# Kernel tuning notes

Hardware: AMD Instinct MI355X
Metric: run time of the kernel (lower is better)

The kernel has to match this reference:

```python
"""One inference step (DEPTH = 2 trunk layers) of a hybrid causal decoder for two request groups sharing the same weights.

Layer 0 (even): ONE combined input projection whose columns feed two parallel head groups:
  A = Conformer convolution module (GLU -> causal depthwise conv width 31 -> channel layernorm -> swish),
  B = native sparse attention (compressed blocks / gathered top-k selected blocks / sliding window, own K/V per branch, sigmoid gates, NoPE).
  Each branch output is multiplied by SiLU of its own gate path; outputs are concatenated into ONE output projection.
Layer 1 (odd): multi-scale causal pooling mixer C (windows 2,4,8,16 on four channel groups, cumulative-sum form, minus the token),
  per-group linear map, per-channel scale, SiLU gate path, output projection.
Every layer: x <- LayerNorm(alpha * x + sublayer(x)), alpha = (2*DEPTH)**0.25 (DeepNorm post-norm).

Inputs:
  x_prompt (BATCH, SEQ, D_MODEL); x_sample (DEC_BATCH, DEC_SEQ, D_MODEL)
  cache_kv_cmp, cache_kv_sel (N_EVEN, N_PHYS_PAGES, PAGE_SIZE, 2, KV_HEADS, HEAD_DIM): paged raw K/V rows
  state_win_kv (N_EVEN, DEC_BATCH, min(WINDOW, PAST_LEN), 2, KV_HEADS, HEAD_DIM)
  state_conv (N_EVEN, DEC_BATCH, CONV_WIDTH - 1, W_CONV)
  state_pool (N_ODD, DEC_BATCH, POOL_MAX - 1, W_POOL)
  page_table (DEC_BATCH, PAST_LEN // PAGE_SIZE) int32
Output tuple:
  y_prompt (BATCH, SEQ, D_MODEL), y_sample (DEC_BATCH, DEC_SEQ, D_MODEL),
  new_kv_cmp_prompt (N_EVEN, BATCH, SEQ, 2, KV_HEADS, HEAD_DIM), new_kv_sel_prompt (same),
  new_win_prompt (N_EVEN, BATCH, min(WINDOW, SEQ), 2, KV_HEADS, HEAD_DIM),
  new_conv_prompt (N_EVEN, BATCH, CONV_WIDTH - 1, W_CONV), new_pool_prompt (N_ODD, BATCH, POOL_MAX - 1, W_POOL),
  new_kv_cmp_sample (N_EVEN, DEC_BATCH, DEC_SEQ, 2, KV_HEADS, HEAD_DIM), new_kv_sel_sample (same),
  new_win_sample (N_EVEN, DEC_BATCH, min(WINDOW, PAST_LEN + DEC_SEQ), 2, KV_HEADS, HEAD_DIM),
  new_conv_sample (N_EVEN, DEC_BATCH, CONV_WIDTH - 1, W_CONV), new_pool_sample (N_ODD, DEC_BATCH, POOL_MAX - 1, W_POOL)
"""
import jax, jax.numpy as jnp
from jax import lax
import numpy as np

D_MODEL = 1024
BATCH = 4
SEQ = 8192
DEPTH = 2
DEC_BATCH = 32
DEC_SEQ = 4
PAST_LEN = 16384
PAGE_SIZE = 128

N_EVEN = (DEPTH + 1) // 2
N_ODD = DEPTH // 2
W_CONV = D_MODEL // 2
CONV_WIDTH = 31
N_HEADS = 8
HEAD_DIM = 64
KV_HEADS = 2
GROUP = N_HEADS // KV_HEADS
W_ATTN = N_HEADS * HEAD_DIM
KV_W = 2 * KV_HEADS * HEAD_DIM
CMP_STRIDE = 16
CMP_BLOCK = 2 * CMP_STRIDE
SEL_BLOCK = 64
N_SEL = 16
WINDOW = 512
Q_BLOCK = 128
W_POOL = D_MODEL
POOL_WINDOWS = (2, 4, 8, 16)
N_POOL_GROUPS = 4
POOL_GROUP_W = W_POOL // N_POOL_GROUPS
POOL_MAX = 16
LN_EPS = 1e-5
NEG_INF = -1e30
SEL_FORCE = 1e9
DEEPNORM_ALPHA = (2 * DEPTH) ** 0.25
DEEPNORM_BETA = (8 * DEPTH) ** -0.25
EVEN_SPLITS = (W_CONV, W_CONV, W_CONV, W_ATTN, KV_W, KV_W, KV_W, 3 * N_HEADS, W_ATTN)
E_IN = 3 * W_CONV + 2 * W_ATTN + 3 * KV_W + 3 * N_HEADS


def layer_norm(x, g, b):
    xf = x.astype(jnp.float32)
    mu = xf.mean(-1, keepdims=True)
    var = jnp.square(xf - mu).mean(-1, keepdims=True)
    y = (xf - mu) * lax.rsqrt(var + LN_EPS) * g.astype(jnp.float32) + b.astype(jnp.float32)
    return y.astype(x.dtype)


def masked_softmax(s, mask):
    s = jnp.where(mask, s.astype(jnp.float32), NEG_INF)
    return jax.nn.softmax(s, axis=-1) * mask


def even_project(x, w_in):
    B, T, _ = x.shape
    h = jnp.einsum('btd,de->bte', x, w_in)
    offsets = np.cumsum(EVEN_SPLITS)[:-1].tolist()
    a_val, a_glu, a_gate, q, kv_c, kv_s, kv_w, g, b_gate = jnp.split(h, offsets, axis=-1)
    kv_shape = (B, T, 2, KV_HEADS, HEAD_DIM)
    u = a_val * jax.nn.sigmoid(a_glu)
    return (u, a_gate, q.reshape(B, T, N_HEADS, HEAD_DIM), kv_c.reshape(kv_shape),
            kv_s.reshape(kv_shape), kv_w.reshape(kv_shape), g.reshape(B, T, N_HEADS, 3), b_gate)


def conv_branch(u_ext, a_gate, conv_w, conv_b, ln_g, ln_b):
    y = lax.conv_general_dilated(u_ext, conv_w[:, None, :], (1,), 'VALID',
                                 dimension_numbers=('NWC', 'WIO', 'NWC'),
                                 feature_group_count=W_CONV) + conv_b
    return jax.nn.silu(layer_norm(y, ln_g, ln_b)) * jax.nn.silu(a_gate)


def compress_kv(kv, w_cmp):
    B, L = kv.shape[:2]
    n_ch = L // CMP_STRIDE
    ch = kv[:, :n_ch * CMP_STRIDE].reshape(B, n_ch, CMP_STRIDE, 2, KV_HEADS, HEAD_DIM)
    kc = (jnp.einsum('bnjchd,jchd->bnchd', ch[:, :-1], w_cmp[:CMP_STRIDE])
          + jnp.einsum('bnjchd,jchd->bnchd', ch[:, 1:], w_cmp[CMP_STRIDE:]))
    kc_end = jnp.arange(n_ch - 1) * CMP_STRIDE + (CMP_BLOCK - 1)
    return kc[:, :, 0], kc[:, :, 1], kc_end


def select_blocks(kv):
    B, L = kv.shape[:2]
    ns = -(-L // SEL_BLOCK)
    kv = jnp.pad(kv, ((0, 0), (0, ns * SEL_BLOCK - L), (0, 0), (0, 0), (0, 0)))
    kv = kv.reshape(B, ns, SEL_BLOCK, 2, KV_HEADS, HEAD_DIM).transpose(3, 0, 4, 1, 2, 5)
    return kv[0], kv[1]


def nsa_block(q, g, q_pos, kc, vc, kc_end, ks, vs, kw, vw, kw_pos):
    B, Q = q.shape[:2]
    qg = q.reshape(B, Q, KV_HEADS, GROUP, HEAD_DIM) * (HEAD_DIM ** -0.5)
    s_c = jnp.einsum('bqhgd,bnhd->bhgqn', qg, kc)
    p_c = masked_softmax(s_c, kc_end[None, :] <= q_pos[:, None])
    o_c = jnp.einsum('bhgqn,bnhd->bqhgd', p_c.astype(vc.dtype), vc)
    ns, nc = ks.shape[2], kc.shape[1]
    per = SEL_BLOCK // CMP_STRIDE
    p_grp = jnp.pad(p_c.sum(2), ((0, 0), (0, 0), (0, 0), (0, per * ns - nc)))
    score = p_grp.reshape(B, KV_HEADS, Q, ns, per)[..., :per - 1].sum(-1)
    blk = jnp.arange(ns)[None, :]
    cur = (q_pos // SEL_BLOCK)[:, None]
    forced = (blk == 0) | ((blk >= cur - 1) & (blk <= cur))
    score = jnp.where(forced, SEL_FORCE, jnp.where(blk <= cur, score, -SEL_FORCE))
    n_top = min(N_SEL, ns)
    _, idx = lax.top_k(score, n_top)
    bi = jnp.arange(B)[:, None, None, None]
    hi = jnp.arange(KV_HEADS)[None, :, None, None]
    n_keys = n_top * SEL_BLOCK
    k_sel = ks[bi, hi, idx].reshape(B, KV_HEADS, Q, n_keys, HEAD_DIM)
    v_sel = vs[bi, hi, idx].reshape(B, KV_HEADS, Q, n_keys, HEAD_DIM)
    pos_sel = (idx[..., None] * SEL_BLOCK + jnp.arange(SEL_BLOCK)).reshape(B, KV_HEADS, Q, n_keys)
    s_s = jnp.einsum('bqhgd,bhqnd->bhgqn', qg, k_sel)
    p_s = masked_softmax(s_s, (pos_sel <= q_pos[:, None])[:, :, None])
    o_s = jnp.einsum('bhgqn,bhqnd->bqhgd', p_s.astype(v_sel.dtype), v_sel)
    rel = q_pos[:, None] - kw_pos[None, :]
    s_w = jnp.einsum('bqhgd,bwhd->bhgqw', qg, kw)
    p_w = masked_softmax(s_w, (rel >= 0) & (rel < WINDOW) & (kw_pos[None, :] >= 0))
    o_w = jnp.einsum('bhgqw,bwhd->bqhgd', p_w.astype(vw.dtype), vw)
    gq = jax.nn.sigmoid(g.reshape(B, Q, KV_HEADS, GROUP, 3).astype(jnp.float32)).astype(q.dtype)
    o = gq[..., 0:1] * o_c + gq[..., 1:2] * o_s + gq[..., 2:3] * o_w
    return o.reshape(B, Q, W_ATTN)


def mixer_out(a_out, b_out, b_gate, w_out):
    h = jnp.concatenate([a_out, b_out * jax.nn.silu(b_gate)], axis=-1)
    return jnp.einsum('bte,ed->btd', h, w_out)


def even_prompt(x, w_in, w_cmp, conv_w, conv_b, ln_g, ln_b, w_out):
    B, T, _ = x.shape
    u, a_gate, q, kv_c, kv_s, kv_w, g, b_gate = even_project(x, w_in)
    u_ext = jnp.pad(u, ((0, 0), (CONV_WIDTH - 1, 0), (0, 0)))
    a_out = conv_branch(u_ext, a_gate, conv_w, conv_b, ln_g, ln_b)
    kc, vc, kc_end = compress_kv(kv_c, w_cmp)
    ks, vs = select_blocks(kv_s)
    kw_pad = jnp.pad(kv_w, ((0, 0), (WINDOW, 0), (0, 0), (0, 0), (0, 0)))
    n_qb = T // Q_BLOCK
    q_b = jnp.swapaxes(q.reshape(B, n_qb, Q_BLOCK, N_HEADS, HEAD_DIM), 0, 1)
    g_b = jnp.swapaxes(g.reshape(B, n_qb, Q_BLOCK, N_HEADS, 3), 0, 1)

    def query_block(args):
        i, q_i, g_i = args
        start = i * Q_BLOCK
        kw_i = lax.dynamic_slice_in_dim(kw_pad, start, WINDOW + Q_BLOCK, axis=1)
        q_pos = start + jnp.arange(Q_BLOCK)
        kw_pos = start - WINDOW + jnp.arange(WINDOW + Q_BLOCK)
        return nsa_block(q_i, g_i, q_pos, kc, vc, kc_end, ks, vs, kw_i[:, :, 0], kw_i[:, :, 1], kw_pos)

    b_out = lax.map(query_block, (jnp.arange(n_qb), q_b, g_b))
    b_out = jnp.swapaxes(b_out, 0, 1).reshape(B, T, W_ATTN)
    y = mixer_out(a_out, b_out, b_gate, w_out)
    return y, kv_c, kv_s, kv_w[:, -min(WINDOW, T):], u_ext[:, -(CONV_WIDTH - 1):]


def even_sample(x, cache_c, cache_s, win_buf, conv_buf, page_table, w_in, w_cmp, conv_w, conv_b, ln_g, ln_b, w_out):
    B, T, _ = x.shape
    past_len = page_table.shape[1] * cache_c.shape[1]
    u, a_gate, q, kv_c, kv_s, kv_w, g, b_gate = even_project(x, w_in)
    u_ext = jnp.concatenate([conv_buf.astype(u.dtype), u], axis=1)
    a_out = conv_branch(u_ext, a_gate, conv_w, conv_b, ln_g, ln_b)

    def paged_rows(cache, new):
        past = cache[page_table].reshape((B, past_len) + cache.shape[2:])
        return jnp.concatenate([past.astype(new.dtype), new], axis=1)

    kc, vc, kc_end = compress_kv(paged_rows(cache_c, kv_c), w_cmp)
    ks, vs = select_blocks(paged_rows(cache_s, kv_s))
    win_ext = jnp.concatenate([win_buf.astype(kv_w.dtype), kv_w], axis=1)
    w_len = win_ext.shape[1]
    q_pos = past_len + jnp.arange(T)
    kw_pos = past_len + T - w_len + jnp.arange(w_len)
    b_out = nsa_block(q, g, q_pos, kc, vc, kc_end, ks, vs, win_ext[:, :, 0], win_ext[:, :, 1], kw_pos)
    y = mixer_out(a_out, b_out, b_gate, w_out)
    return y, kv_c, kv_s, win_ext[:, -min(WINDOW, w_len):], u_ext[:, -(CONV_WIDTH - 1):]


def pool_mixer(x, buf, pos0, w_in, w_grp, scale, w_out):
    B, T, _ = x.shape
    v, gate = jnp.split(jnp.einsum('btd,de->bte', x, w_in), 2, axis=-1)
    P = POOL_MAX - 1
    ext = jnp.concatenate([buf.astype(v.dtype), v], axis=1)
    cs = jnp.pad(jnp.cumsum(ext.astype(jnp.float32), axis=1), ((0, 0), (1, 0), (0, 0)))
    pos = pos0 + jnp.arange(T)
    means = []
    for gi, w in enumerate(POOL_WINDOWS):
        c0, c1 = gi * POOL_GROUP_W, (gi + 1) * POOL_GROUP_W
        win_sum = cs[:, P + 1:P + 1 + T, c0:c1] - cs[:, P + 1 - w:P + 1 - w + T, c0:c1]
        cnt = jnp.minimum(pos + 1, w).astype(jnp.float32)[None, :, None]
        means.append(win_sum / cnt)
    mean = jnp.stack(means, axis=2)
    d = (mean - v.reshape(B, T, N_POOL_GROUPS, POOL_GROUP_W).astype(jnp.float32)).astype(v.dtype)
    mixed = jnp.einsum('btgc,gce->btge', d, w_grp).reshape(B, T, W_POOL) * scale
    y = jnp.einsum('bte,ed->btd', mixed * jax.nn.silu(gate), w_out)
    return y, ext[:, -P:]


def setup_inputs(seed: int = 0) -> dict:
    key = jax.random.key(seed)
    ks = jax.random.split(key, 24)
    n_pages = PAST_LEN // PAGE_SIZE
    n_phys = (DEC_BATCH * n_pages * 5) // 4
    win_buf = min(WINDOW, PAST_LEN)
    nrm = jax.random.normal
    f32 = jnp.float32
    page_table = jax.random.permutation(ks[0], n_phys)[:DEC_BATCH * n_pages].reshape(DEC_BATCH, n_pages).astype(jnp.int32)
    cache_shape = (N_EVEN, n_phys, PAGE_SIZE, 2, KV_HEADS, HEAD_DIM)
    return {
        'x_prompt': nrm(ks[1], (BATCH, SEQ, D_MODEL), f32),
        'x_sample': nrm(ks[2], (DEC_BATCH, DEC_SEQ, D_MODEL), f32),
        'cache_kv_cmp': nrm(ks[3], cache_shape, f32),
        'cache_kv_sel': nrm(ks[4], cache_shape, f32),
        'state_win_kv': nrm(ks[5], (N_EVEN, DEC_BATCH, win_buf, 2, KV_HEADS, HEAD_DIM), f32),
        'state_conv': 0.5 * nrm(ks[6], (N_EVEN, DEC_BATCH, CONV_WIDTH - 1, W_CONV), f32),
        'state_pool': nrm(ks[7], (N_ODD, DEC_BATCH, POOL_MAX - 1, W_POOL), f32),
        'page_table': page_table,
        'w_in_even': nrm(ks[8], (N_EVEN, D_MODEL, E_IN), f32) * D_MODEL ** -0.5,
        'w_cmp': (1.0 + 0.1 * nrm(ks[9], (N_EVEN, CMP_BLOCK, 2, KV_HEADS, HEAD_DIM), f32)) / CMP_BLOCK,
        'conv_w': nrm(ks[10], (N_EVEN, CONV_WIDTH, W_CONV), f32) * CONV_WIDTH ** -0.5,
        'conv_b': 0.02 * nrm(ks[11], (N_EVEN, W_CONV), f32),
        'conv_ln_g': 1.0 + 0.05 * nrm(ks[12], (N_EVEN, W_CONV), f32),
        'conv_ln_b': 0.02 * nrm(ks[13], (N_EVEN, W_CONV), f32),
        'w_out_even': nrm(ks[14], (N_EVEN, W_CONV + W_ATTN, D_MODEL), f32) * (W_CONV + W_ATTN) ** -0.5 * DEEPNORM_BETA,
        'w_in_odd': nrm(ks[15], (N_ODD, D_MODEL, 2 * W_POOL), f32) * D_MODEL ** -0.5,
        'w_pool_grp': nrm(ks[16], (N_ODD, N_POOL_GROUPS, POOL_GROUP_W, POOL_GROUP_W), f32) * POOL_GROUP_W ** -0.5,
        'pool_scale': 1.0 + 0.05 * nrm(ks[17], (N_ODD, W_POOL), f32),
        'w_out_odd': nrm(ks[18], (N_ODD, W_POOL, D_MODEL), f32) * W_POOL ** -0.5 * DEEPNORM_BETA,
        'ln_g': 1.0 + 0.05 * nrm(ks[19], (DEPTH, D_MODEL), f32),
        'ln_b': 0.02 * nrm(ks[20], (DEPTH, D_MODEL), f32),
    }


def reference(x_prompt, x_sample, cache_kv_cmp, cache_kv_sel, state_win_kv, state_conv, state_pool, page_table,
              w_in_even, w_cmp, conv_w, conv_b, conv_ln_g, conv_ln_b, w_out_even,
              w_in_odd, w_pool_grp, pool_scale, w_out_odd, ln_g, ln_b):
    xp, xs = x_prompt, x_sample
    past_len = page_table.shape[1] * cache_kv_cmp.shape[2]
    kvc_p, kvs_p, win_p, conv_p, pool_p = [], [], [], [], []
    kvc_s, kvs_s, win_s, conv_s, pool_s = [], [], [], [], []
    for layer in range(DEPTH):
        j = layer // 2
        if layer % 2 == 0:
            dp, a1, a2, a3, a4 = even_prompt(xp, w_in_even[j], w_cmp[j], conv_w[j], conv_b[j],
                                             conv_ln_g[j], conv_ln_b[j], w_out_even[j])
            ds, b1, b2, b3, b4 = even_sample(xs, cache_kv_cmp[j], cache_kv_sel[j], state_win_kv[j], state_conv[j],
                                             page_table, w_in_even[j], w_cmp[j], conv_w[j], conv_b[j],
                                             conv_ln_g[j], conv_ln_b[j], w_out_even[j])
            kvc_p.append(a1); kvs_p.append(a2); win_p.append(a3); conv_p.append(a4)
            kvc_s.append(b1); kvs_s.append(b2); win_s.append(b3); conv_s.append(b4)
        else:
            buf0 = jnp.zeros((xp.shape[0], POOL_MAX - 1, W_POOL), xp.dtype)
            dp, a5 = pool_mixer(xp, buf0, 0, w_in_odd[j], w_pool_grp[j], pool_scale[j], w_out_odd[j])
            ds, b5 = pool_mixer(xs, state_pool[j], past_len, w_in_odd[j], w_pool_grp[j], pool_scale[j], w_out_odd[j])
            pool_p.append(a5); pool_s.append(b5)
        xp = layer_norm(DEEPNORM_ALPHA * xp + dp, ln_g[layer], ln_b[layer])
        xs = layer_norm(DEEPNORM_ALPHA * xs + ds, ln_g[layer], ln_b[layer])
    return (xp, xs,
            jnp.stack(kvc_p), jnp.stack(kvs_p), jnp.stack(win_p), jnp.stack(conv_p), jnp.stack(pool_p),
            jnp.stack(kvc_s), jnp.stack(kvs_s), jnp.stack(win_s), jnp.stack(conv_s), jnp.stack(pool_s))
```

## Files before the change

kernel.hip:

```cpp
#include <hip/hip_runtime.h>
#include <cstdio>
#include <cstdint>

#ifndef N_LAUNCH_MODE
#define N_LAUNCH_MODE 1
#endif

#define LAS __attribute__((address_space(3)))
#define GAS __attribute__((address_space(1)))
typedef unsigned short bf16_t;
typedef short bf16x8 __attribute__((ext_vector_type(8)));
typedef short s16x4 __attribute__((ext_vector_type(4)));
typedef float f32x4 __attribute__((ext_vector_type(4)));
typedef float f32x2 __attribute__((ext_vector_type(2)));
typedef float f32x16 __attribute__((ext_vector_type(16)));
typedef unsigned u32x4 __attribute__((ext_vector_type(4)));
typedef unsigned u32x2 __attribute__((ext_vector_type(2)));

constexpr int DM = 1024, NBATCH = 4, SEQ = 8192, MP = NBATCH * SEQ, DB = 32, DS = 4, MS = DB * DS, MR = MP + MS, MA = 33024;
constexpr int PAST = 16384, PAGE = 128, NPAGES = PAST / PAGE;
constexpr int WC = 512, WA = 512, KVW = 256, E_IN = 3352, N1 = 3584;
constexpr float LN_EPS = 1e-5f, ALPHA = 1.41421356237309515f;
constexpr float C2 = 0.125f * 1.4426950408889634f;
constexpr float NEGB = -1e30f;
constexpr size_t O_Y = 0, O_YS = 33554432, O_KC = O_YS + 131072, O_KSEL = O_KC + 8388608, O_WIN = O_KSEL + 8388608, O_CONV = O_WIN + 524288,
                 O_POOL = O_CONV + 61440, O_KCS = O_POOL + 61440, O_KSS = O_KCS + 32768, O_WINS = O_KSS + 32768, O_CONVS = O_WINS + 4194304,
                 O_POOLS = O_CONVS + 491520, O_TOTAL = O_POOLS + 491520;
constexpr size_t MiB = 1u << 20;
constexpr size_t WS_CTL = 0, CTL_ZERO_BYTES = 1 * MiB;
constexpr size_t WS_W1T = 2 * MiB, WS_W2T = 9 * MiB, WS_W3T = 11 * MiB, WS_W4T = 15 * MiB, WS_W5T = 16 * MiB, WS_KC = 18 * MiB, WS_SELM = 19 * MiB, WS_SELMS = 20 * MiB,
                 WS_G = 21 * MiB, WS_KCS = 25 * MiB, WS_XA = 48 * MiB, WS_U = 113 * MiB, WS_AG = 146 * MiB, WS_Q = 179 * MiB, WS_BG = 212 * MiB, WS_KS = 245 * MiB,
                 WS_KW = 262 * MiB, WS_OC = 279 * MiB, WS_H2 = 312 * MiB, WS_DP = 377 * MiB, WS_X1 = 507 * MiB, WS_X1A = 636 * MiB, WS_V = 701 * MiB, WS_GT = 766 * MiB,
                 WS_DM = 831 * MiB, WS_MX = 896 * MiB, WS_DP2 = 961 * MiB, WS_END = 1091 * MiB;
constexpr int CW_BAR = 4096;

constexpr int NWAVES = 8, NTHR = 512;
constexpr int LDS_BYTES = 147456, RING_BYTES = 131072, MISC_OFF = RING_BYTES + 320;

struct Prm {
    const float *x_prompt, *x_sample, *cache_c, *cache_s, *state_win, *state_conv, *state_pool;
    const int* page_table;
    const float *w_in_even, *w_cmp, *conv_w, *conv_b, *conv_ln_g, *conv_ln_b, *w_out_even, *w_in_odd, *w_grp, *pool_scale, *w_out_odd, *ln_g, *ln_b;
    float* out; unsigned char* ws;
    int ph_lo, ph_hi;
};

__device__ __forceinline__ unsigned f2bf(float f) { unsigned u = __builtin_bit_cast(unsigned, f); return (u + 0x7fffu + ((u >> 16) & 1u)) >> 16; }
__device__ __forceinline__ unsigned pk2(float lo, float hi) { return f2bf(lo) | (f2bf(hi) << 16); }
__device__ __forceinline__ float bf2f(unsigned short h) { return __builtin_bit_cast(float, (unsigned)h << 16); }
__device__ __forceinline__ float bflo(unsigned w) { return __builtin_bit_cast(float, w << 16); }
__device__ __forceinline__ float bfhi(unsigned w) { return __builtin_bit_cast(float, w & 0xffff0000u); }
__device__ __forceinline__ float sigmoidf_(float x) { return __builtin_amdgcn_rcpf(1.0f + __expf(-x)); }
__device__ __forceinline__ float siluf_(float x) { return x * sigmoidf_(x); }
__device__ __forceinline__ float ex2(float x) { return __builtin_amdgcn_exp2f(x); }
__device__ __forceinline__ float wave_sum(float v) {
#pragma unroll
    for (int o = 1; o < 64; o <<= 1) v += __shfl_xor(v, o);
    return v;
}
__device__ __forceinline__ float wave_max(float v) {
#pragma unroll
    for (int o = 1; o < 64; o <<= 1) v = fmaxf(v, __shfl_xor(v, o));
    return v;
}
__device__ __forceinline__ int crow(int r, int hi) { return (r & 3) + 8 * (r >> 2) + 4 * hi; }
#define LDS_WAIT() asm volatile("s_waitcnt lgkmcnt(0)" ::: "memory")

namespace pg8 {
constexpr int BM = 256, BK = 64, HALF = 128, HTB = HALF * BK * 2, STAGE_BYTES = 8 * HTB, NXCD = 8, WGM = 8;
__host__ __device__ __forceinline__ int lds_byte(int r, int c) { const int st = (r >> 4) * 2 + (c >> 5), rr = r & 15, cc = c & 31, ob = rr * 64 + cc * 2; return st * 1024 + (ob ^ (((ob >> 9) & 1) << 5)); }
__host__ __device__ __forceinline__ void stage_rc(int b, int& R, int& C) { const int st = b / 1024, sb = b % 1024, swz = sb ^ (((sb >> 9) & 1) << 5); R = (st >> 1) * 16 + swz / 64; C = (st & 1) * 32 + (swz % 64) / 2; }
__host__ __device__ __forceinline__ int perm32(int rho) { const int n = rho >> 4, i = rho & 15; return 8 * (i >> 2) + 4 * n + (i & 3); }
struct Unit { int pm, pn; };
struct Gemm { const bf16_t* A; const bf16_t* Bt; int lda, ldb, K, a_pn_off; };
struct StaticOrder {
    int nM, nN, nwg, G, c;
    __host__ __device__ void init(int M, int N, int G_, int c_) { nM = M / BM; nN = N / BM; nwg = nM * nN; G = G_; c = c_; }
    __host__ __device__ bool next(int i, Unit& u) const {
        const long L = (long)i * G + c; if (L >= nwg) return false;
        int wgid = (int)L; { const int q = nwg / NXCD, r = nwg % NXCD, xcd = wgid % NXCD, off = wgid / NXCD; wgid = (xcd < r ? xcd * (q + 1) : r * (q + 1) + (xcd - r) * q) + off; }
        const int nig = WGM * nN, gid = wgid / nig, fm = gid * WGM, gsz = (nM - fm) < WGM ? (nM - fm) : WGM;
        u.pm = fm + ((wgid % nig) % gsz); u.pn = (wgid % nig) / gsz; return true;
    }
};
template <class Epi, class Sched, bool ALIGN_EPI = true>
__device__ __forceinline__ void gemm_phase(LAS unsigned char* lds, const Gemm g, const Sched& S, const Epi& E, const int tid) {
    const int wid = __builtin_amdgcn_readfirstlane(tid >> 6), lane = tid & 63, wr = wid >> 2, wc = wid & 3, fr = lane & 15, fq = lane >> 4;
    const int K = g.K, nt = K / BK;
    unsigned voffA[2], voffB[2];
#pragma unroll
    for (int i = 0; i < 2; ++i) { int R, C; stage_rc(tid * 16 + i * 8192, R, C); const int Rb = Epi::PERM ? ((R & ~31) + perm32(R & 31)) : R;
        voffA[i] = (unsigned)(R * g.lda + C) * 2u; voffB[i] = (unsigned)(Rb * g.ldb + C) * 2u; }
    const size_t kstep = (size_t)(BK * 2);
    const size_t hstepA = (size_t)HALF * g.lda * 2, hstepB = (size_t)HALF * g.ldb * 2;
    const size_t tstepA = 2 * hstepA, tstepB = 2 * hstepB;
    const unsigned ldsw = (unsigned)wid * 1024u;
    const int aoff = lds_byte(wr * 64 + fr, fq * 8), boff = lds_byte(wc * 32 + fr, fq * 8);
#define PG8_SA(b, h) (((b) * 2 + (h)) * HTB)
#define PG8_SB(b, h) ((4 + (b) * 2 + (h)) * HTB)
#define PG8_STAGE(bufoff, gbase, voff) do { _Pragma("unroll") for (int _i = 0; _i < 2; ++_i) \
        __builtin_amdgcn_global_load_lds((const unsigned*)((const char*)(gbase) + (voff)[_i]), (LAS unsigned*)(lds + (bufoff) + ldsw + _i * 8192), 16, 0, 0); } while (0)
#define PG8_LDA(dst, b, h) do { _Pragma("unroll") for (int m = 0; m < 4; ++m) _Pragma("unroll") for (int k = 0; k < 2; ++k) dst[m][k] = *(const LAS bf16x8*)(lds + PG8_SA(b, h) + aoff + m * 2048 + k * 1024); } while (0)
#define PG8_LDB(dst, b, h) do { _Pragma("unroll") for (int n = 0; n < 2; ++n) _Pragma("unroll") for (int k = 0; k < 2; ++k) dst[n][k] = *(const LAS bf16x8*)(lds + PG8_SB(b, h) + boff + n * 2048 + k * 1024); } while (0)
#define PG8_MMA(ai, bj, At, Bt) do { __builtin_amdgcn_s_setprio(1); _Pragma("unroll") for (int m = 0; m < 4; ++m) _Pragma("unroll") for (int n = 0; n < 2; ++n) _Pragma("unroll") for (int k = 0; k < 2; ++k) \
        acc[ai][bj][m][n] = __builtin_amdgcn_mfma_f32_16x16x32_bf16(Bt[n][k], At[m][k], acc[ai][bj][m][n], 0, 0, 0); __builtin_amdgcn_s_setprio(0); } while (0)
#define PG8_WAIT_V(n) asm volatile("s_waitcnt vmcnt(" #n ")" ::: "memory")
#define PG8_WAIT_L(n) asm volatile("s_waitcnt lgkmcnt(" #n ")" ::: "memory")
#define PG8_BAR __builtin_amdgcn_s_barrier()
#define PG8_SCHED __builtin_amdgcn_sched_barrier(0)
    Unit cur, nxt; int ui = 0;
    if (!S.next(0, cur)) return;
    f32x4 acc[2][2][4][2];
#pragma unroll
    for (int a = 0; a < 2; ++a)
#pragma unroll
        for (int b = 0; b < 2; ++b)
#pragma unroll
            for (int m = 0; m < 4; ++m)
#pragma unroll
                for (int n = 0; n < 2; ++n) acc[a][b][m][n] = (f32x4){0.f, 0.f, 0.f, 0.f};
    bf16x8 At[4][2], B0[2][2], B1[2][2];
    const char* cA = (const char*)g.A + (size_t)cur.pm * tstepA + (size_t)cur.pn * g.a_pn_off * 2; const char* cB = (const char*)g.Bt + (size_t)cur.pn * tstepB;
    {
        PG8_STAGE(PG8_SB(0, 0), cB, voffB); PG8_STAGE(PG8_SB(0, 1), cB + hstepB, voffB); PG8_STAGE(PG8_SA(0, 0), cA, voffA); PG8_STAGE(PG8_SA(0, 1), cA + hstepA, voffA);
        if (wr == 1) PG8_BAR;
        PG8_WAIT_V(2); PG8_BAR;
        PG8_STAGE(PG8_SB(1, 0), cB + kstep, voffB); PG8_STAGE(PG8_SA(1, 0), cA + kstep, voffA); PG8_STAGE(PG8_SB(1, 1), cB + hstepB + kstep, voffB);
        PG8_WAIT_V(6); PG8_BAR;
    }
    for (;;) {
        const bool has_next = S.next(ui + 1, nxt);
        const char* nA = has_next ? (const char*)g.A + (size_t)nxt.pm * tstepA + (size_t)nxt.pn * g.a_pn_off * 2 : cA; const char* nB = has_next ? (const char*)g.Bt + (size_t)nxt.pn * tstepB : cB;
        for (int t = 0; t < nt; t += 2) {
            const bool last = (t == nt - 2);
            const char* a1 = cA + (size_t)(t + 1) * kstep;
            const char* a2 = last ? nA : cA + (size_t)(t + 2) * kstep; const char* b2 = last ? nB : cB + (size_t)(t + 2) * kstep;
            const char* a3 = a2 + kstep; const char* b3 = b2 + kstep;
            PG8_LDB(B0, 0, 0); PG8_LDB(B1, 0, 1); PG8_SCHED; PG8_LDA(At, 0, 0); PG8_STAGE(PG8_SA(1, 1), a1 + hstepA, voffA);
            PG8_WAIT_V(8); PG8_WAIT_L(0); PG8_BAR; PG8_MMA(0, 0, At, B0); PG8_MMA(0, 1, At, B1); PG8_BAR; PG8_SCHED;
            PG8_LDA(At, 0, 1); PG8_STAGE(PG8_SB(0, 0), b2, voffB); PG8_STAGE(PG8_SB(0, 1), b2 + hstepB, voffB); PG8_STAGE(PG8_SA(0, 0), a2, voffA);
            PG8_WAIT_V(8); PG8_WAIT_L(0); PG8_BAR; PG8_MMA(1, 0, At, B0); PG8_MMA(1, 1, At, B1); PG8_BAR; PG8_SCHED;
            PG8_LDB(B0, 1, 0); PG8_LDB(B1, 1, 1); PG8_SCHED; PG8_LDA(At, 1, 0); PG8_STAGE(PG8_SA(0, 1), a2 + hstepA, voffA);
            PG8_WAIT_V(8); PG8_WAIT_L(0); PG8_BAR; PG8_MMA(0, 0, At, B0); PG8_MMA(0, 1, At, B1); PG8_BAR; PG8_SCHED;
            PG8_LDA(At, 1, 1); PG8_STAGE(PG8_SB(1, 0), b3, voffB); PG8_STAGE(PG8_SB(1, 1), b3 + hstepB, voffB); PG8_STAGE(PG8_SA(1, 0), a3, voffA);
            PG8_WAIT_V(8); PG8_WAIT_L(0); PG8_BAR; PG8_MMA(1, 0, At, B0); PG8_MMA(1, 1, At, B1); PG8_BAR; PG8_SCHED;
        }
        if constexpr (ALIGN_EPI) { if (wr == 0) PG8_BAR; }
        E(acc, cur, wr, wc, fr, fq);
        if (!has_next) break;
#pragma unroll
        for (int a = 0; a < 2; ++a)
#pragma unroll
            for (int b = 0; b < 2; ++b)
#pragma unroll
                for (int m = 0; m < 4; ++m)
#pragma unroll
                    for (int n = 0; n < 2; ++n) acc[a][b][m][n] = (f32x4){0.f, 0.f, 0.f, 0.f};
        cur = nxt; cA = nA; cB = nB; ++ui;
        if constexpr (ALIGN_EPI) { if (wr == 1) PG8_BAR; }
    }
    PG8_WAIT_V(0);
    if constexpr (!ALIGN_EPI) { if (wr == 0) PG8_BAR; }
    PG8_BAR;
#undef PG8_SA
#undef PG8_SB
#undef PG8_STAGE
#undef PG8_LDA
#undef PG8_LDB
#undef PG8_MMA
#undef PG8_WAIT_V
#undef PG8_WAIT_L
#undef PG8_BAR
#undef PG8_SCHED
}
}

__device__ __forceinline__ void st8bf(bf16_t* p, f32x4 a, f32x4 b) { u32x4 w; w.x = pk2(a[0], a[1]); w.y = pk2(a[2], a[3]); w.z = pk2(b[0], b[1]); w.w = pk2(b[2], b[3]); *(u32x4*)p = w; }
__device__ __forceinline__ f32x4 sig4(f32x4 v) { f32x4 r; r[0] = sigmoidf_(v[0]); r[1] = sigmoidf_(v[1]); r[2] = sigmoidf_(v[2]); r[3] = sigmoidf_(v[3]); return r; }

struct Epi1 {
    static constexpr bool PERM = true;
    bf16_t *U, *AG, *Q, *KS, *KW, *BG; float* G; float* out;
    __device__ __forceinline__ void operator()(const f32x4 (&acc)[2][2][4][2], const pg8::Unit& u, int wr, int wc, int fr, int fq) const {
        const int pn = u.pn, cw = wc * 32 + 8 * fq;
#pragma unroll
        for (int ai = 0; ai < 2; ++ai)
#pragma unroll
            for (int m = 0; m < 4; ++m) {
                const int row = u.pm * 256 + ai * 128 + wr * 64 + m * 16 + fr;
                if (row >= MR) continue;
                const bool smp = row >= MP;
                const int b = smp ? (row - MP) >> 2 : row >> 13, t = smp ? (row - MP) & 3 : row & (SEQ - 1);
                if (pn < 4) {
                    f32x4 v0 = acc[ai][0][m][0] * sig4(acc[ai][1][m][0]), v1 = acc[ai][0][m][1] * sig4(acc[ai][1][m][1]);
                    const int col = pn * 128 + cw;
                    st8bf(U + (size_t)row * 512 + col, v0, v1);
                    float* o = nullptr;
                    if (!smp) { if (t >= SEQ - 30) o = out + O_CONV + ((size_t)b * 30 + (t - (SEQ - 30))) * 512 + col; }
                    else o = out + O_CONVS + ((size_t)b * 30 + 26 + t) * 512 + col;
                    if (o) { *(f32x4*)o = v0; *(f32x4*)(o + 4) = v1; }
                } else if (pn < 6 || pn == 11 || pn == 12) {
                    bf16_t* dst = (pn < 6 ? AG : BG) + (size_t)row * 512 + (pn < 6 ? pn - 4 : pn - 11) * 256 + cw;
#pragma unroll
                    for (int bj = 0; bj < 2; ++bj) { const f32x4 a = acc[ai][bj][m][0], c = acc[ai][bj][m][1]; st8bf(dst + bj * 128, a * sig4(a), c * sig4(c)); }
                } else if (pn < 8) {
                    bf16_t* dst = Q + (size_t)row * 512 + (pn - 6) * 256 + cw;
#pragma unroll
                    for (int bj = 0; bj < 2; ++bj) st8bf(dst + bj * 128, acc[ai][bj][m][0] * C2, acc[ai][bj][m][1] * C2);
                } else if (pn == 8) {
                    float* o = (smp ? out + O_KCS + (size_t)(row - MP) * 256 : out + O_KC + (size_t)row * 256) + cw;
#pragma unroll
                    for (int bj = 0; bj < 2; ++bj) { *(f32x4*)(o + bj * 128) = acc[ai][bj][m][0]; *(f32x4*)(o + bj * 128 + 4) = acc[ai][bj][m][1]; }
                } else if (pn == 9) {
                    float* o = (smp ? out + O_KSS + (size_t)(row - MP) * 256 : out + O_KSEL + (size_t)row * 256) + cw;
                    bf16_t* dst = KS + (size_t)row * 256 + cw;
#pragma unroll
                    for (int bj = 0; bj < 2; ++bj) { *(f32x4*)(o + bj * 128) = acc[ai][bj][m][0]; *(f32x4*)(o + bj * 128 + 4) = acc[ai][bj][m][1]; st8bf(dst + bj * 128, acc[ai][bj][m][0], acc[ai][bj][m][1]); }
                } else if (pn == 10) {
                    float* o = nullptr;
                    if (!smp) { if (t >= SEQ - 512) o = out + O_WIN + ((size_t)b * 512 + (t - (SEQ - 512))) * 256 + cw; }
                    else o = out + O_WINS + ((size_t)b * 512 + 508 + t) * 256 + cw;
                    bf16_t* dst = KW + (size_t)row * 256 + cw;
#pragma unroll
                    for (int bj = 0; bj < 2; ++bj) { st8bf(dst + bj * 128, acc[ai][bj][m][0], acc[ai][bj][m][1]);
                        if (o) { *(f32x4*)(o + bj * 128) = acc[ai][bj][m][0]; *(f32x4*)(o + bj * 128 + 4) = acc[ai][bj][m][1]; } }
                } else {
                    if (wc == 0 && fq < 3) { float* o = G + (size_t)row * 24 + 8 * fq; *(f32x4*)o = sig4(acc[ai][0][m][0]); *(f32x4*)(o + 4) = sig4(acc[ai][0][m][1]); }
                }
            }
    }
};
struct EpiF32 {
    static constexpr bool PERM = false;
    float* O; int ldc;
    __device__ __forceinline__ void operator()(const f32x4 (&acc)[2][2][4][2], const pg8::Unit& u, int wr, int wc, int fr, int fq) const {
#pragma unroll
        for (int ai = 0; ai < 2; ++ai)
#pragma unroll
            for (int m = 0; m < 4; ++m) {
                const int row = u.pm * 256 + ai * 128 + wr * 64 + m * 16 + fr;
                if (row >= MR) continue;
                float* o = O + (size_t)row * ldc + u.pn * 256 + wc * 32 + 4 * fq;
#pragma unroll
                for (int bj = 0; bj < 2; ++bj)
#pragma unroll
                    for (int n = 0; n < 2; ++n) *(f32x4*)(o + bj * 128 + n * 16) = acc[ai][bj][m][n];
            }
    }
};
struct Epi3 {
    static constexpr bool PERM = true;
    bf16_t *V, *GT; float* out;
    __device__ __forceinline__ void operator()(const f32x4 (&acc)[2][2][4][2], const pg8::Unit& u, int wr, int wc, int fr, int fq) const {
        const int pn = u.pn, cw = wc * 32 + 8 * fq;
#pragma unroll
        for (int ai = 0; ai < 2; ++ai)
#pragma unroll
            for (int m = 0; m < 4; ++m) {
                const int row = u.pm * 256 + ai * 128 + wr * 64 + m * 16 + fr;
                if (row >= MR) continue;
                const bool smp = row >= MP;
                const int b = smp ? (row - MP) >> 2 : row >> 13, t = smp ? (row - MP) & 3 : row & (SEQ - 1);
                if (pn < 4) {
                    const int col = pn * 256 + cw;
                    float* o = nullptr;
                    if (!smp) { if (t >= SEQ - 15) o = out + O_POOL + ((size_t)b * 15 + (t - (SEQ - 15))) * 1024 + col; }
                    else o = out + O_POOLS + ((size_t)b * 15 + 11 + t) * 1024 + col;
#pragma unroll
                    for (int bj = 0; bj < 2; ++bj) { st8bf(V + (size_t)row * 1024 + col + bj * 128, acc[ai][bj][m][0], acc[ai][bj][m][1]);
                        if (o) { *(f32x4*)(o + bj * 128) = acc[ai][bj][m][0]; *(f32x4*)(o + bj * 128 + 4) = acc[ai][bj][m][1]; } }
                } else {
                    bf16_t* dst = GT + (size_t)row * 1024 + (pn - 4) * 256 + cw;
#pragma unroll
                    for (int bj = 0; bj < 2; ++bj) { const f32x4 a = acc[ai][bj][m][0], c = acc[ai][bj][m][1]; st8bf(dst + bj * 128, a * sig4(a), c * sig4(c)); }
                }
            }
    }
};
struct Epi4 {
    static constexpr bool PERM = true;
    const bf16_t* GT; const float* scale; bf16_t* MX;
    __device__ __forceinline__ void operator()(const f32x4 (&acc)[2][2][4][2], const pg8::Unit& u, int wr, int wc, int fr, int fq) const {
        const int cw = u.pn * 256 + wc * 32 + 8 * fq;
#pragma unroll
        for (int ai = 0; ai < 2; ++ai)
#pragma unroll
            for (int m = 0; m < 4; ++m) {
                const int row = u.pm * 256 + ai * 128 + wr * 64 + m * 16 + fr;
                if (row >= MR) continue;
#pragma unroll
                for (int bj = 0; bj < 2; ++bj) {
                    const int col = cw + bj * 128;
                    const u32x4 gw = *(const u32x4*)(GT + (size_t)row * 1024 + col);
                    const f32x4 s0 = *(const f32x4*)(scale + col), s1 = *(const f32x4*)(scale + col + 4);
                    f32x4 a = acc[ai][bj][m][0] * s0, c = acc[ai][bj][m][1] * s1;
                    a[0] *= bflo(gw.x); a[1] *= bfhi(gw.x); a[2] *= bflo(gw.y); a[3] *= bfhi(gw.y);
                    c[0] *= bflo(gw.z); c[1] *= bfhi(gw.z); c[2] *= bflo(gw.w); c[3] *= bfhi(gw.w);
                    st8bf(MX + (size_t)row * 1024 + col, a, c);
                }
            }
    }
};
#define XB_TMO      128
#define XB_XCNT(j)  (256  + 64 * (j))
#define XB_XSUB(j)  (1280 + 64 * (j))
#define XB_XGEN(j)  (2304 + 64 * (j))
#define XB_TOP      3328
#define XB_TOPGEN   3392
#define XCD_BAR_WORDS 3456
#define XB_SPIN_CAP (1u << 18)

__device__ __forceinline__ unsigned xb_ld(unsigned* p)              { return __hip_atomic_load(p, __ATOMIC_RELAXED, __HIP_MEMORY_SCOPE_AGENT); }
__device__ __forceinline__ unsigned xb_add(unsigned* p, unsigned v) { return __hip_atomic_fetch_add(p, v, __ATOMIC_RELAXED, __HIP_MEMORY_SCOPE_AGENT); }
__device__ __forceinline__ unsigned xb_xcc_id() { return (unsigned)__builtin_amdgcn_s_getreg((3 << 11) | 20) & 0xFu; }
#define XB_SPIN(cond, bar) do { unsigned _sp = 0; while (cond) { __builtin_amdgcn_s_sleep(1); \
    if ((++_sp & 255u) == 0u) { if (xb_ld(&(bar)[XB_TMO])) break; if (_sp > XB_SPIN_CAP) { atomicAdd(&(bar)[XB_TMO], 1u); break; } } } } while (0)

struct XcdBarrier {
    unsigned* bar; unsigned x;
    volatile LAS unsigned* st;
};

__device__ __forceinline__ XcdBarrier xcd_barrier_post(unsigned* bar, volatile LAS unsigned* st) {
    XcdBarrier b; b.bar = bar; b.x = xb_xcc_id(); b.st = st;
    if (threadIdx.x == 0) (void)xb_add(&bar[XB_XCNT(b.x)], 1u);
    return b;
}
__device__ __forceinline__ void xcd_barrier_complete(unsigned* bar, unsigned x, unsigned& nloc, unsigned& nx) {
    const unsigned G = gridDim.x * gridDim.y * gridDim.z;
    unsigned sum, cnt, mine, sp = 0u;
    for (;;) {
        sum = 0u; cnt = 0u; mine = 0u;
#pragma unroll
        for (unsigned j = 0; j < 16; ++j) { const unsigned c = xb_ld(&bar[XB_XCNT(j)]); sum += c; cnt += (c > 0u) ? 1u : 0u; mine = (j == x) ? c : mine; }
        if (sum == G) break;
        __builtin_amdgcn_s_sleep(1);
        if ((++sp & 255u) == 0u) { if (xb_ld(&bar[XB_TMO])) break; if (sp > XB_SPIN_CAP) { atomicAdd(&bar[XB_TMO], 1u); break; } }
    }
    nloc = mine > 0u ? mine : 1u; nx = cnt > 0u ? cnt : 1u;
}

__device__ __forceinline__ void xcd_barrier(const XcdBarrier& b) {
    asm volatile("s_waitcnt vmcnt(0)" ::: "memory");
    __syncthreads();
    if (threadIdx.x == 0) {
        unsigned* bar = b.bar;
        __builtin_amdgcn_s_waitcnt(0);
        unsigned nloc = b.st[0], nx = b.st[1];
        if (nloc == 0u) { xcd_barrier_complete(bar, b.x, nloc, nx); b.st[0] = nloc; b.st[1] = nx; }
        const unsigned old = xb_add(&bar[XB_XSUB(b.x)], 1u);
        const unsigned gen = old / nloc;
        if (old + 1u == (gen + 1u) * nloc) {
            __builtin_amdgcn_fence(__ATOMIC_RELEASE, "agent");
            asm volatile("s_waitcnt vmcnt(0)" ::: "memory");
            const unsigned og = xb_add(&bar[XB_TOP], 1u);
            const unsigned tg = og / nx;
            if (og + 1u == (tg + 1u) * nx) xb_add(&bar[XB_TOPGEN], 1u);
            else XB_SPIN(xb_ld(&bar[XB_TOPGEN]) == tg, bar);
            __builtin_amdgcn_fence(__ATOMIC_ACQUIRE, "agent");
            xb_add(&bar[XB_XGEN(b.x)], 1u);
            asm volatile("s_waitcnt vmcnt(0)" ::: "memory");
        } else {
            XB_SPIN(xb_ld(&bar[XB_XGEN(b.x)]) == gen, bar);
            __builtin_amdgcn_fence(__ATOMIC_ACQUIRE, "agent");
            asm volatile("s_waitcnt vmcnt(0)" ::: "memory");
        }
    }
    __syncthreads();
}

struct Ctx { LAS unsigned char* lds; int tid, lane, wave, G, bid; };

__device__ __forceinline__ int w1_src_col(int blk) {
    const int p = blk >> 3, r = (blk & 7) * 32;
    if (p < 4) return r < 128 ? 128 * p + r : 512 + 128 * p + (r - 128);
    if (p < 6) return 1024 + 256 * (p - 4) + r;
    if (p < 8) return 1536 + 256 * (p - 6) + r;
    if (p == 8) return 2048 + r;
    if (p == 9) return 2304 + r;
    if (p == 10) return 2560 + r;
    if (p < 13) return 2840 + 256 * (p - 11) + r;
    return r == 0 ? 2816 : -1;
}
__device__ __forceinline__ void p0_transpose_item(const float* W, int Nsrc, bf16_t* WT, int Kdst, int k0, int src_col0, int dst_row0, LAS float* scr, int lane) {
#pragma unroll 8
    for (int i = 0; i < 32; ++i) { const int kk = 2 * i + (lane >> 5); scr[kk * 33 + (lane & 31)] = (src_col0 >= 0) ? W[(size_t)(k0 + kk) * Nsrc + src_col0 + (lane & 31)] : 0.f; }
    LDS_WAIT();
    const int c = lane & 7;
#pragma unroll
    for (int j = 0; j < 4; ++j) { const int n = (lane >> 3) + 8 * j; const LAS float* s = scr + (8 * c) * 33 + n;
        u32x4 o; o.x = pk2(s[0 * 33], s[1 * 33]); o.y = pk2(s[2 * 33], s[3 * 33]); o.z = pk2(s[4 * 33], s[5 * 33]); o.w = pk2(s[6 * 33], s[7 * 33]);
        *(u32x4*)(WT + (size_t)(dst_row0 + n) * Kdst + k0 + 8 * c) = o; }
    LDS_WAIT();
}
template <class RowPtr>
__device__ __forceinline__ void compress_task(const RowPtr& rp, int nrows, int p, const LAS float* wl, bf16_t* dst, int nmax, int lane) {
    f32x4 Aprev = (f32x4){0.f, 0.f, 0.f, 0.f};
    for (int i = 0; i <= 8; ++i) {
        const int r0 = 128 * p + 16 * i;
        if (r0 >= nrows) break;
        f32x4 v[16];
#pragma unroll
        for (int j = 0; j < 16; ++j) v[j] = __builtin_nontemporal_load((const f32x4*)(rp(r0 + j)) + lane);
        f32x4 A = (f32x4){0.f, 0.f, 0.f, 0.f}, B = A;
#pragma unroll
        for (int j = 0; j < 16; ++j) { const f32x4 wa = *(const LAS f32x4*)(wl + j * 256 + 4 * lane), wb = *(const LAS f32x4*)(wl + (16 + j) * 256 + 4 * lane); A += v[j] * wa; B += v[j] * wb; }
        if (i >= 1) { const int n = 8 * p + i - 1; if (n < nmax) { const f32x4 s = Aprev + B; u32x2 o; o.x = pk2(s[0], s[1]); o.y = pk2(s[2], s[3]); *(u32x2*)(dst + (size_t)n * 256 + 4 * lane) = o; } }
        Aprev = A;
    }
}
struct RowsPaged { const float* cache; const int* pt; __device__ __forceinline__ const float* operator()(int r) const { return cache + ((size_t)pt[r >> 7] * PAGE + (r & (PAGE - 1))) * 256; } };
struct RowsFlat { const float* base; __device__ __forceinline__ const float* operator()(int r) const { return base + (size_t)r * 256; } };

__device__ __forceinline__ void load_wcmp(const Prm& P, Ctx& C, LAS float* wl) { for (int i = C.tid; i < 32 * 256 / 4; i += NTHR) ((LAS f32x4*)wl)[i] = ((const f32x4*)P.w_cmp)[i]; }

__device__ __forceinline__ void phase_prologue(const Prm& P, Ctx& C) {
    unsigned char* ws = P.ws;
    const int gw = C.bid * NWAVES + C.wave, NGW = C.G * NWAVES;
    LAS float* wl = (LAS float*)(C.lds + 73728);
    load_wcmp(P, C, wl);
    __syncthreads();
    bf16_t* KCS = (bf16_t*)(ws + WS_KCS);
    for (int tk = gw; tk < DB * NPAGES; tk += NGW) {
        const int b = tk >> 7, p = tk & 127;
        RowsPaged rp{P.cache_c, P.page_table + b * NPAGES};
        compress_task(rp, PAST, p, wl, KCS + (size_t)b * 1024 * 256, 1023, C.lane);
        if (p == 127) *(u32x2*)(KCS + ((size_t)b * 1024 + 1023) * 256 + 4 * C.lane) = (u32x2){0u, 0u};
    }
    LAS float* scr = (LAS float*)(C.lds + C.wave * 8704);
    for (int it = gw; it < 3968; it += NGW) {
        int r = it;
        if (r < 1792) { const int blk = r >> 4, kb = r & 15; p0_transpose_item(P.w_in_even, E_IN, (bf16_t*)(ws + WS_W1T), 1024, 64 * kb, w1_src_col(blk), 32 * blk, scr, C.lane); continue; } r -= 1792;
        if (r < 512) { const int blk = r >> 4, kb = r & 15; p0_transpose_item(P.w_out_even, 1024, (bf16_t*)(ws + WS_W2T), 1024, 64 * kb, 32 * blk, 32 * blk, scr, C.lane); continue; } r -= 512;
        if (r < 1024) { const int blk = r >> 4, kb = r & 15; p0_transpose_item(P.w_in_odd, 2048, (bf16_t*)(ws + WS_W3T), 1024, 64 * kb, 32 * blk, 32 * blk, scr, C.lane); continue; } r -= 1024;
        if (r < 128) { const int g = r >> 5, rr = r & 31, blk = rr >> 2, kb = rr & 3; p0_transpose_item(P.w_grp + g * 65536, 256, (bf16_t*)(ws + WS_W4T) + g * 65536, 256, 64 * kb, 32 * blk, 32 * blk, scr, C.lane); continue; } r -= 128;
        { const int blk = r >> 4, kb = r & 15; p0_transpose_item(P.w_out_odd, 1024, (bf16_t*)(ws + WS_W5T), 1024, 64 * kb, 32 * blk, 32 * blk, scr, C.lane); }
    }
    bf16_t* XA = (bf16_t*)(ws + WS_XA);
    for (int m = gw; m < MA; m += NGW) {
        const float* src = m < MP ? P.x_prompt + (size_t)m * DM : (m < MR ? P.x_sample + (size_t)(m - MP) * DM : nullptr);
#pragma unroll
        for (int j = 0; j < 4; ++j) { f32x4 v = src ? *(const f32x4*)(src + 4 * C.lane + 256 * j) : (f32x4){0.f, 0.f, 0.f, 0.f};
            u32x2 o; o.x = pk2(v[0], v[1]); o.y = pk2(v[2], v[3]); *(u32x2*)(XA + (size_t)m * DM + 4 * C.lane + 256 * j) = o; }
    }
    const int gt = C.bid * NTHR + C.tid, NGT = C.G * NTHR;
    for (int i = gt; i < DB * 508 * 64; i += NGT) { const int b = i / (508 * 64), r = i % (508 * 64); ((f32x4*)(P.out + O_WINS + (size_t)b * 512 * 256))[r] = ((const f32x4*)(P.state_win + ((size_t)b * 512 + 4) * 256))[r]; }
    for (int i = gt; i < DB * 26 * 128; i += NGT) { const int b = i / (26 * 128), r = i % (26 * 128); ((f32x4*)(P.out + O_CONVS + (size_t)b * 30 * 512))[r] = ((const f32x4*)(P.state_conv + ((size_t)b * 30 + 4) * 512))[r]; }
    for (int i = gt; i < DB * 11 * 256; i += NGT) { const int b = i / (11 * 256), r = i % (11 * 256); ((f32x4*)(P.out + O_POOLS + (size_t)b * 15 * 1024))[r] = ((const f32x4*)(P.state_pool + ((size_t)b * 15 + 4) * 1024))[r]; }
    for (int i = gt; i < (MA - MR) * 1024 / 8; i += NGT) ((u32x4*)(ws + WS_H2 + (size_t)MR * 1024 * 2))[i] = (u32x4){0u, 0u, 0u, 0u};
}

template <int NT, bool SMP>
__device__ __forceinline__ void conv_body(const Prm& P, Ctx& C, int b, int t0) {
    const int c = C.tid;
    const bf16_t* U = (const bf16_t*)(P.ws + WS_U);
    const int row0 = SMP ? MP + 4 * b : b * SEQ + t0;
    float uu[30 + NT];
#pragma unroll
    for (int i = 0; i < 30 + NT; ++i) {
        if (SMP) uu[i] = i < 30 ? P.state_conv[((size_t)b * 30 + i) * 512 + c] : bf2f(U[(size_t)(row0 + i - 30) * 512 + c]);
        else { const int ti = t0 - 30 + i; uu[i] = ti >= 0 ? bf2f(U[(size_t)(row0 + i - 30) * 512 + c]) : 0.f; }
    }
    float w[31];
#pragma unroll
    for (int k = 0; k < 31; ++k) w[k] = P.conv_w[k * 512 + c];
    const float bias = P.conv_b[c];
    LAS float* y = (LAS float*)C.lds;
#pragma unroll
    for (int i = 0; i < NT; ++i) { float a = bias;
#pragma unroll
        for (int k = 0; k < 31; ++k) a += w[k] * uu[i + k];
        y[i * 512 + c] = a; }
    __syncthreads();
    const bf16_t* AG = (const bf16_t*)(P.ws + WS_AG); bf16_t* H2 = (bf16_t*)(P.ws + WS_H2);
    for (int i = C.wave; i < NT; i += NWAVES) {
        float v[8], s = 0.f;
#pragma unroll
        for (int j = 0; j < 8; ++j) { v[j] = y[i * 512 + C.lane + 64 * j]; s += v[j]; }
        const float mean = wave_sum(s) * (1.f / 512.f); float q = 0.f;
#pragma unroll
        for (int j = 0; j < 8; ++j) { v[j] -= mean; q += v[j] * v[j]; }
        const float rstd = 1.f / sqrtf(wave_sum(q) * (1.f / 512.f) + LN_EPS);
        const size_t row = (size_t)(row0 + i);
#pragma unroll
        for (int j = 0; j < 8; ++j) { const int cc = C.lane + 64 * j; float z = v[j] * rstd * P.conv_ln_g[cc] + P.conv_ln_b[cc]; z = siluf_(z) * bf2f(AG[row * 512 + cc]); H2[row * 1024 + cc] = (bf16_t)f2bf(z); }
    }
    __syncthreads();
}
__device__ __forceinline__ void phase_conv(const Prm& P, Ctx& C) {
    LAS float* wl = (LAS float*)(C.lds + 73728);
    load_wcmp(P, C, wl);
    __syncthreads();
    for (int un = C.bid; un < 1024 + DB; un += C.G) {
        if (un < 1024) conv_body<32, false>(P, C, un >> 8, (un & 255) * 32);
        else conv_body<4, true>(P, C, un - 1024, 0);
    }
    const int gw = C.bid * NWAVES + C.wave, NGW = C.G * NWAVES;
    bf16_t* KC = (bf16_t*)(P.ws + WS_KC);
    for (int tk = gw; tk < NBATCH * 64; tk += NGW) {
        const int b = tk >> 6, p = tk & 63;
        RowsFlat rp{P.out + O_KC + (size_t)b * SEQ * 256};
        compress_task(rp, SEQ, p, wl, KC + (size_t)b * 512 * 256, 511, C.lane);
        if (p == 63) *(u32x2*)(KC + ((size_t)b * 512 + 511) * 256 + 4 * C.lane) = (u32x2){0u, 0u};
    }
}

template <int LAYER>
__device__ __forceinline__ void phase_ln(const Prm& P, Ctx& C) {
    const int gw = C.bid * NWAVES + C.wave, NGW = C.G * NWAVES;
    const float* dp = (const float*)(P.ws + (LAYER == 0 ? WS_DP : WS_DP2));
    const float* gam = P.ln_g + LAYER * DM; const float* bet = P.ln_b + LAYER * DM;
    for (int m = gw; m < MR; m += NGW) {
        const float* xin = LAYER == 0 ? (m < MP ? P.x_prompt + (size_t)m * DM : P.x_sample + (size_t)(m - MP) * DM) : (const float*)(P.ws + WS_X1) + (size_t)m * DM;
        float* of = LAYER == 0 ? (float*)(P.ws + WS_X1) + (size_t)m * DM : (m < MP ? P.out + O_Y + (size_t)m * DM : P.out + O_YS + (size_t)(m - MP) * DM);
        f32x4 v[4]; float s = 0.f;
#pragma unroll
        for (int j = 0; j < 4; ++j) { const f32x4 a = *(const f32x4*)(xin + 4 * C.lane + 256 * j), d = *(const f32x4*)(dp + (size_t)m * DM + 4 * C.lane + 256 * j); v[j] = a * ALPHA + d; s += (v[j][0] + v[j][1]) + (v[j][2] + v[j][3]); }
        const float mean = wave_sum(s) * (1.f / DM); float q = 0.f;
#pragma unroll
        for (int j = 0; j < 4; ++j) { v[j] = v[j] - mean; q += (v[j][0] * v[j][0] + v[j][1] * v[j][1]) + (v[j][2] * v[j][2] + v[j][3] * v[j][3]); }
        const float rstd = 1.f / sqrtf(wave_sum(q) * (1.f / DM) + LN_EPS);
#pragma unroll
        for (int j = 0; j < 4; ++j) { const f32x4 gg = *(const f32x4*)(gam + 4 * C.lane + 256 * j), bb = *(const f32x4*)(bet + 4 * C.lane + 256 * j); const f32x4 o = v[j] * rstd * gg + bb;
            *(f32x4*)(of + 4 * C.lane + 256 * j) = o;
            if (LAYER == 0) { u32x2 w; w.x = pk2(o[0], o[1]); w.y = pk2(o[2], o[3]); *(u32x2*)((bf16_t*)(P.ws + WS_X1A) + (size_t)m * DM + 4 * C.lane + 256 * j) = w; } }
    }
}

__device__ __forceinline__ void phase_pool(const Prm& P, Ctx& C) {
    const bf16_t* V = (const bf16_t*)(P.ws + WS_V); bf16_t* D = (bf16_t*)(P.ws + WS_DM);
    const int gt = C.bid * NTHR + C.tid, NGT = C.G * NTHR;
    for (int i = gt; i < MR * 128; i += NGT) {
        const int row = i >> 7, c0 = (i & 127) * 8, w = 2 << (c0 >> 8);
        float s[8];
#pragma unroll
        for (int e = 0; e < 8; ++e) s[e] = 0.f;
        float cnt;
        if (row < MP) {
            const int t = row & (SEQ - 1); const int nk = t + 1 < w ? t + 1 : w; cnt = (float)nk;
            for (int k = 0; k < nk; ++k) { const u32x4 x = *(const u32x4*)(V + (size_t)(row - k) * 1024 + c0);
                s[0] += bflo(x.x); s[1] += bfhi(x.x); s[2] += bflo(x.y); s[3] += bfhi(x.y); s[4] += bflo(x.z); s[5] += bfhi(x.z); s[6] += bflo(x.w); s[7] += bfhi(x.w); }
        } else {
            const int b = (row - MP) >> 2, ts = (row - MP) & 3; cnt = (float)w;
            for (int k = 0; k < w; ++k) { const int e = 15 + ts - k;
                if (e >= 15) { const u32x4 x = *(const u32x4*)(V + (size_t)(MP + 4 * b + e - 15) * 1024 + c0);
                    s[0] += bflo(x.x); s[1] += bfhi(x.x); s[2] += bflo(x.y); s[3] += bfhi(x.y); s[4] += bflo(x.z); s[5] += bfhi(x.z); s[6] += bflo(x.w); s[7] += bfhi(x.w); }
                else { const float* sp = P.state_pool + ((size_t)b * 15 + e) * 1024 + c0; const f32x4 a = *(const f32x4*)sp, d = *(const f32x4*)(sp + 4);
                    s[0] += a[0]; s[1] += a[1]; s[2] += a[2]; s[3] += a[3]; s[4] += d[0]; s[5] += d[1]; s[6] += d[2]; s[7] += d[3]; } }
        }
        const u32x4 x = *(const u32x4*)(V + (size_t)row * 1024 + c0); const float inv = 1.f / cnt;
        u32x4 o; o.x = pk2(s[0] * inv - bflo(x.x), s[1] * inv - bfhi(x.x)); o.y = pk2(s[2] * inv - bflo(x.y), s[3] * inv - bfhi(x.y));
        o.z = pk2(s[4] * inv - bflo(x.z), s[5] * inv - bfhi(x.z)); o.w = pk2(s[6] * inv - bflo(x.w), s[7] * inv - bfhi(x.w));
        *(u32x4*)(D + (size_t)row * 1024 + c0) = o;
    }
}

#define MFMA32(a, b, c) __builtin_amdgcn_mfma_f32_32x32x16_bf16((a), (b), (c), 0, 0, 0)
__device__ __forceinline__ bf16x8 pack8(const f32x16& p, int base) {
    u32x4 w; w.x = pk2(p[base + 0], p[base + 1]); w.y = pk2(p[base + 2], p[base + 3]); w.z = pk2(p[base + 4], p[base + 5]); w.w = pk2(p[base + 6], p[base + 7]);
    return __builtin_bit_cast(bf16x8, w);
}

template <int NBL>
__device__ __forceinline__ unsigned topk_select(const LAS float* sc  , int sub, int cur) {
    unsigned v[NBL]; unsigned candm = 0u, forced = 0u;
#pragma unroll
    for (int e = 0; e < NBL; ++e) { const int j = sub * NBL + e; const bool cand = (j >= 1) && (j <= cur - 2);
        v[e] = cand ? __float_as_uint(sc[j]) : 0u; if (cand) candm |= 1u << e;
        if (j == 0 || j == cur || (j == cur - 1 && cur >= 1)) forced |= 1u << e; }
    const int nf = cur == 0 ? 1 : (cur == 1 ? 2 : 3), kk = 16 - nf, ncand = cur - 2 > 0 ? cur - 2 : 0;
    unsigned prefix = 0u;
    for (int bit = 30; bit >= 0; --bit) {
        const unsigned trial = prefix | (1u << bit); int cnt = 0;
#pragma unroll
        for (int e = 0; e < NBL; ++e) cnt += (v[e] >= trial) ? 1 : 0;
        cnt += __shfl_xor(cnt, 1); cnt += __shfl_xor(cnt, 2); cnt += __shfl_xor(cnt, 4);
        if (cnt >= kk) prefix = trial;
    }
    unsigned gt = 0u, eq = 0u;
#pragma unroll
    for (int e = 0; e < NBL; ++e) { if ((candm >> e) & 1u) { if (v[e] > prefix) gt |= 1u << e; else if (v[e] == prefix) eq |= 1u << e; } }
    int ngt = __popc(gt); ngt += __shfl_xor(ngt, 1); ngt += __shfl_xor(ngt, 2); ngt += __shfl_xor(ngt, 4);
    const int eqc = __popc(eq); int inc = eqc;
    { int t1 = __shfl_up(inc, 1, 8); if (sub >= 1) inc += t1; t1 = __shfl_up(inc, 2, 8); if (sub >= 2) inc += t1; t1 = __shfl_up(inc, 4, 8); if (sub >= 4) inc += t1; }
    int take = (kk - ngt) - (inc - eqc); take = take < 0 ? 0 : (take > eqc ? eqc : take);
    unsigned seleq = 0u, tmp = eq;
    for (int i = 0; i < take; ++i) { const unsigned low = tmp & (0u - tmp); seleq |= low; tmp ^= low; }
    const unsigned sel = (ncand <= kk) ? candm : (gt | seleq);
    return sel | forced;
}

template <bool SMP>
__device__ __forceinline__ void cmp_wave_task(const Prm& P, int task, LAS float* sc, int lane) {
    constexpr int NBLK = SMP ? 256 : 128, NBL = NBLK / 8;
    const int q = lane & 31, hi = lane >> 5, slot = q >> 2, g = q & 3;
    int b, kvh, tg = 0;
    if (SMP) { b = task >> 1; kvh = task & 1; } else { const int bk = task >> 10; tg = task & 1023; b = bk >> 1; kvh = bk & 1; }
    const int tok = SMP ? (slot < 3 ? slot : 3) : 8 * tg + slot;
    const size_t row = SMP ? (size_t)(MP + 4 * b + tok) : (size_t)b * SEQ + tok;
    const int head = 4 * kvh + g;
    const int nvq = SMP ? 1023 : (tok >= 31 ? ((tok - 31) >> 4) + 1 : 0);
    const int tlast = 8 * tg + 7;
    const int nvmax = SMP ? 1023 : (tlast >= 31 ? ((tlast - 31) >> 4) + 1 : 0);
    const int ntile = (nvmax + 31) >> 5;
    const bf16_t* Kb = SMP ? (const bf16_t*)(P.ws + WS_KCS) + (size_t)b * 1024 * 256 + kvh * 64 : (const bf16_t*)(P.ws + WS_KC) + (size_t)b * 512 * 256 + kvh * 64;
    const bf16_t* Vb = Kb + 128;
    const bf16_t* Qp = (const bf16_t*)(P.ws + WS_Q) + row * 512 + head * 64 + 8 * hi;
    bf16x8 qf[4];
#pragma unroll
    for (int s = 0; s < 4; ++s) qf[s] = *(const bf16x8*)(Qp + 16 * s);
    float m = NEGB, l = 0.f;
    for (int tile = 0; tile < ntile; ++tile) {
        const bf16_t* kp = Kb + (size_t)(32 * tile + q) * 256 + 8 * hi;
        f32x16 S = {};
#pragma unroll
        for (int s = 0; s < 4; ++s) S = MFMA32(*(const bf16x8*)(kp + 16 * s), qf[s], S);
        float tmax = NEGB;
#pragma unroll
        for (int r = 0; r < 16; ++r) { const bool valid = (32 * tile + crow(r, hi)) < nvq; S[r] = valid ? S[r] : NEGB; tmax = fmaxf(tmax, S[r]); }
        const float mn = fmaxf(m, tmax); float ps = 0.f;
#pragma unroll
        for (int r = 0; r < 16; ++r) ps += (S[r] > -1e29f) ? ex2(S[r] - mn) : 0.f;
        l = l * ex2(m - mn) + ps; m = mn;
    }
    { const float mo = __shfl_xor(m, 32), lo = __shfl_xor(l, 32); const float M = fmaxf(m, mo); l = l * ex2(m - M) + lo * ex2(mo - M); m = M; }
    const float invl = l > 0.f ? 1.f / l : 0.f;
    for (int i = lane; i < 8 * NBLK; i += 64) sc[i] = 0.f;
    LDS_WAIT();
    f32x16 o[2]; o[0] = f32x16{}; o[1] = f32x16{};
    for (int tile = 0; tile < ntile; ++tile) {
        const bf16_t* kp = Kb + (size_t)(32 * tile + q) * 256 + 8 * hi;
        f32x16 S = {};
#pragma unroll
        for (int s = 0; s < 4; ++s) S = MFMA32(*(const bf16x8*)(kp + 16 * s), qf[s], S);
#pragma unroll
        for (int r = 0; r < 16; ++r) { const bool valid = (32 * tile + crow(r, hi)) < nvq; S[r] = valid ? ex2(S[r] - m) * invl : 0.f; }
#pragma unroll
        for (int i = 0; i < 4; ++i) { float v = S[4 * i] + S[4 * i + 1] + S[4 * i + 2]; v += __shfl_xor(v, 1); v += __shfl_xor(v, 2); if (g == 0) sc[slot * NBLK + 8 * tile + 2 * i + hi] = v; }
        bf16x8 pf[2]; pf[0] = pack8(S, 0); pf[1] = pack8(S, 8);
#pragma unroll
        for (int dblk = 0; dblk < 2; ++dblk)
#pragma unroll
            for (int ks = 0; ks < 2; ++ks) {
                bf16x8 vf;
#pragma unroll
                for (int e = 0; e < 8; ++e) vf[e] = (short)Vb[(size_t)(32 * tile + 16 * ks + 8 * (e >> 2) + 4 * hi + (e & 3)) * 256 + 32 * dblk + q];
                o[dblk] = MFMA32(vf, pf[ks], o[dblk]);
            }
    }
    if (!SMP || slot < 4) {
        const float gate = ((const float*)(P.ws + WS_G))[row * 24 + head * 3 + 0];
        bf16_t* op = (bf16_t*)(P.ws + WS_OC) + row * 512 + head * 64;
#pragma unroll
        for (int dblk = 0; dblk < 2; ++dblk)
#pragma unroll
            for (int i = 0; i < 4; ++i) { u32x2 w; w.x = pk2(o[dblk][4 * i] * gate, o[dblk][4 * i + 1] * gate); w.y = pk2(o[dblk][4 * i + 2] * gate, o[dblk][4 * i + 3] * gate);
                *(u32x2*)(op + 32 * dblk + 8 * i + 4 * hi) = w; }
    }
    LDS_WAIT();
    {
        const int slot2 = lane >> 3, sub = lane & 7;
        const int tok2 = SMP ? (slot2 < 3 ? slot2 : 3) : 8 * tg + slot2;
        const int cur = SMP ? 256 : tok2 >> 6;
        unsigned bits = topk_select<NBL>(sc + slot2 * NBLK, sub, cur);
        if (SMP) { if (slot2 < 4) ((unsigned*)(P.ws + WS_SELMS))[((size_t)(4 * b + slot2) * 2 + kvh) * 8 + sub] = bits; }
        else { bits = (sub & 1) ? bits << 16 : bits; bits |= __shfl_xor(bits, 1);
            if (!(sub & 1)) ((unsigned*)(P.ws + WS_SELM))[(((size_t)b * SEQ + tok2) * 2 + kvh) * 4 + (sub >> 1)] = bits; }
    }
    LDS_WAIT();
}
__device__ __forceinline__ void phase_cmp(const Prm& P, Ctx& C) {
    LAS float* sc = (LAS float*)(C.lds + C.wave * 8192);
    const int gw = C.bid * NWAVES + C.wave, NGW = C.G * NWAVES;
    int it = 0;
    for (int task = gw; task < 8192; task += NGW, ++it) {
        const int tg = task & 1023; const int t2 = (task & ~1023) | ((it & 1) ? 1023 - tg : tg);
        cmp_wave_task<false>(P, t2, sc, C.lane);
    }
    if (gw < 64) cmp_wave_task<true>(P, gw, sc, C.lane);
}

__device__ __forceinline__ void sample_attn_task(const Prm& P, Ctx& C, int task) {
    const int b = task >> 3, kvh = (task >> 2) & 1, ts = task & 3; const size_t row = (size_t)MP + 4 * b + ts;
    LAS float* qs = (LAS float*)C.lds;
    LAS float* part = (LAS float*)(C.lds + 1024);
    LAS float* res = (LAS float*)(C.lds + 1024 + 8 * 4 * 66 * 4);
    LAS int* blist = (LAS int*)(C.lds + 1024 + 8 * 4 * 66 * 4 + 2048);
    const int lane = C.lane, tid = C.tid;
    __syncthreads();
    if (tid < 256) qs[tid] = bf2f(((const bf16_t*)(P.ws + WS_Q))[row * 512 + (4 * kvh + (tid >> 6)) * 64 + (tid & 63)]);
    if (tid == 0) { const unsigned* mk = (const unsigned*)(P.ws + WS_SELMS) + (row - MP) * 16 + kvh * 8; int n = 0;
        for (int w = 0; w < 8; ++w) { unsigned x = mk[w]; while (x && n < 15) { const int bit = __ffs(x) - 1; blist[n++] = 32 * w + bit; x &= x - 1; } }
        while (n < 15) blist[n++] = 0;
        blist[15] = 256; }
    __syncthreads();
#pragma unroll 1
    for (int br = 0; br < 2; ++br) {
        float m[4], l[4], o[4];
#pragma unroll
        for (int gq = 0; gq < 4; ++gq) { m[gq] = NEGB; l[gq] = 0.f; o[gq] = 0.f; }
        const int nseg = br == 0 ? 16 : 9;
#pragma unroll 1
        for (int si = C.wave; si < nseg; si += NWAVES) {
            const float* base; bool valid; int nk = 64;
            if (br == 0) { const int j = blist[si];
                if (j < 256) { const int phys = P.page_table[b * NPAGES + (j >> 1)]; base = P.cache_s + ((size_t)phys * PAGE + (j & 1) * 64) * 256; valid = true; }
                else { base = P.out + O_KSS + (size_t)(b * 4) * 256; valid = lane <= ts; nk = 4; } }
            else { if (si < 8) { base = P.state_win + ((size_t)b * 512 + 64 * si) * 256; valid = (64 * si + lane) >= 1 + ts; }
                else { base = P.out + O_WINS + ((size_t)b * 512 + 508) * 256; valid = lane <= ts; nk = 4; } }
            float s[4] = {0.f, 0.f, 0.f, 0.f};
            if (lane < nk) { const f32x4* kp = (const f32x4*)(base + (size_t)lane * 256 + kvh * 64);
#pragma unroll 4
                for (int c4 = 0; c4 < 16; ++c4) { const f32x4 kv = kp[c4];
#pragma unroll
                    for (int gq = 0; gq < 4; ++gq) { const f32x4 qv = *(const LAS f32x4*)(qs + gq * 64 + 4 * c4); s[gq] += kv[0] * qv[0] + kv[1] * qv[1] + kv[2] * qv[2] + kv[3] * qv[3]; } } }
            valid = valid && lane < nk;
            float p[4];
#pragma unroll
            for (int gq = 0; gq < 4; ++gq) { const float sv = valid ? s[gq] : NEGB; const float mx = wave_max(sv); const float mn = fmaxf(m[gq], mx), a = ex2(m[gq] - mn);
                p[gq] = valid ? ex2(sv - mn) : 0.f; l[gq] = l[gq] * a + p[gq]; o[gq] *= a; m[gq] = mn; }
            const float* vb = base + 128 + kvh * 64 + lane;
#pragma unroll 4
            for (int k = 0; k < nk; ++k) { const float vv = vb[(size_t)k * 256];
#pragma unroll
                for (int gq = 0; gq < 4; ++gq) o[gq] += __uint_as_float(__builtin_amdgcn_readlane(__float_as_uint(p[gq]), k)) * vv; }
        }
#pragma unroll
        for (int gq = 0; gq < 4; ++gq) { const float lt = wave_sum(l[gq]); LAS float* pp = part + (C.wave * 4 + gq) * 66; if (lane == 0) { pp[0] = m[gq]; pp[1] = lt; } pp[2 + lane] = o[gq]; }
        __syncthreads();
        if (tid < 256) { const int gq = tid >> 6, d = tid & 63; float M = NEGB;
            for (int w = 0; w < 8; ++w) M = fmaxf(M, part[(w * 4 + gq) * 66]);
            float L = 0.f, O = 0.f;
            for (int w = 0; w < 8; ++w) { const LAS float* pp = part + (w * 4 + gq) * 66; const float f = ex2(pp[0] - M); L += pp[1] * f; O += pp[2 + d] * f; }
            res[(br * 4 + gq) * 64 + d] = L > 0.f ? O / L : 0.f; }
        __syncthreads();
    }
    if (tid < 256) { const int gq = tid >> 6, d = tid & 63, head = 4 * kvh + gq; const float* G = (const float*)(P.ws + WS_G) + row * 24 + head * 3;
        float v = bf2f(((const bf16_t*)(P.ws + WS_OC))[row * 512 + head * 64 + d]) + G[1] * res[gq * 64 + d] + G[2] * res[(4 + gq) * 64 + d];
        v *= bf2f(((const bf16_t*)(P.ws + WS_BG))[row * 512 + head * 64 + d]);
        ((bf16_t*)(P.ws + WS_H2))[row * 1024 + 512 + head * 64 + d] = (bf16_t)f2bf(v); }
}

namespace at2 {
constexpr int QBLK = 32, QB = 256, KVBLK = 64, KP = 256, QP = 512;
constexpr int NSLOT = 3, SLOTB = 8192;
constexpr int WSB = 768;
constexpr int LDS_K = 0, LDS_V = NSLOT * SLOTB, LDS_WS = 2 * NSLOT * SLOTB, LDS_OST = LDS_WS + 8 * WSB, LDS_OS2 = LDS_OST + 8 * 4096, LDS_END = LDS_OS2 + 8 * 4096;
static_assert(LDS_END <= RING_BYTES, "attention LDS");
typedef LAS const char* lds_cptr;
typedef short v4i16_t __attribute__((ext_vector_type(4)));
typedef float f32x2_t __attribute__((ext_vector_type(2))); typedef __bf16 bf16x2_t __attribute__((ext_vector_type(2)));
#define SBAR() __builtin_amdgcn_sched_barrier(0)
#define WAIT_BAR(N) asm volatile("s_waitcnt vmcnt(" #N ") lgkmcnt(0)\n\ts_barrier":::"memory")
__device__ __forceinline__ void glds16(const void* sbase  , unsigned voff, unsigned lds_dst) { unsigned keep;
  asm volatile("s_mov_b32 %0, m0\n\ts_mov_b32 m0, %3\n\ts_nop 0\n\tglobal_load_lds_dwordx4 %1, %2\n\ts_mov_b32 m0, %0" : "=&s"(keep) : "v"(voff), "s"(sbase), "s"(lds_dst) : "memory"); }
__device__ __forceinline__ float max3f(float a, float b, float c) { float r; asm("v_max3_f32 %0, %1, %2, %3" : "=v"(r) : "v"(a), "v"(b), "v"(c)); return r; }
__device__ __forceinline__ float max2f(float a, float b) { float r; asm("v_max_f32_e32 %0, %1, %2" : "=v"(r) : "v"(a), "v"(b)); return r; }
__device__ __forceinline__ float fadd_s(float a, float b) { float r; asm("v_add_f32_e32 %0, %1, %2" : "=v"(r) : "v"(a), "v"(b)); return r; }
__device__ __forceinline__ float fsub_s(float a, float b) { float r; asm("v_sub_f32_e32 %0, %1, %2" : "=v"(r) : "v"(a), "v"(b)); return r; }
__device__ __forceinline__ unsigned cvtpk_s(float lo, float hi) { f32x2_t v = {lo, hi}; bf16x2_t b = __builtin_convertvector(v, bf16x2_t); return __builtin_bit_cast(unsigned, b); }
__device__ __forceinline__ void cmask(f32x16& p0, f32x16& p1, int jb, int qrel, int hi, float NEG) {
  asm volatile("" : "+v"(qrel));
  const int kb = 64 * jb + 4 * hi;
#pragma unroll
  for (int r = 0; r < 16; ++r) { const int kv = kb + (r & 3) + 8 * (r >> 2); if (kv > qrel) p0[r] = NEG; if (kv + 32 > qrel) p1[r] = NEG; }
}
__device__ __forceinline__ void lmask(f32x16& p0, f32x16& p1, int t, int qrel, int hi, float NEG) {
  asm volatile("" : "+v"(qrel));
  const int kb = 64 * t + 4 * hi;
#pragma unroll
  for (int r = 0; r < 16; ++r) { const int kv = kb + (r & 3) + 8 * (r >> 2); if (kv <= qrel) p0[r] = NEG; if (kv + 32 <= qrel) p1[r] = NEG; }
}
__device__ __forceinline__ void kload8(bf16x8* kf, lds_cptr kp) {
  kf[0] = *(const LAS bf16x8*)(kp);        kf[1] = *(const LAS bf16x8*)(kp + 512);
  kf[2] = *(const LAS bf16x8*)(kp + 2048); kf[3] = *(const LAS bf16x8*)(kp + 2560);
  kf[4] = *(const LAS bf16x8*)(kp + 4096); kf[5] = *(const LAS bf16x8*)(kp + 4608);
  kf[6] = *(const LAS bf16x8*)(kp + 6144); kf[7] = *(const LAS bf16x8*)(kp + 6656);
}
__device__ __forceinline__ void kload2(bf16x8* kf, lds_cptr kp, int j) { kf[2 * j] = *(const LAS bf16x8*)(kp + j * 2048); kf[2 * j + 1] = *(const LAS bf16x8*)(kp + j * 2048 + 512); }
__device__ __forceinline__ s16x4 vtr(lds_cptr p) { return __builtin_bit_cast(s16x4, __builtin_amdgcn_ds_read_tr16_b64_v4i16((LAS v4i16_t*)p)); }
__device__ __forceinline__ float rowmax(const f32x16& p0, const f32x16& p1) {
  float a = max3f(p0[0], p0[1], p1[0]), b = max3f(p0[2], p0[3], p1[1]); a = max3f(a, p1[2], p1[3]);
#pragma unroll
  for (int r = 4; r < 16; r += 4) { a = max3f(a, p0[r], p0[r + 1]); b = max3f(b, p0[r + 2], p0[r + 3]); a = max3f(a, p1[r], p1[r + 1]); b = max3f(b, p1[r + 2], p1[r + 3]); }
  const float m = max2f(a, b);
  auto rr = __builtin_amdgcn_permlane32_swap(__float_as_uint(m), __float_as_uint(m), false, false);
  return max2f(__uint_as_float(rr[0]), __uint_as_float(rr[1]));
}
__device__ __forceinline__ void pv(f32x16* o, int vb, bf16x8 pa0, bf16x8 pa1, bf16x8 pa2, bf16x8 pa3) {
#pragma unroll
  for (int d0 = 0; d0 < 2; ++d0) { s16x4 lo[4], hi[4];
#pragma unroll
    for (int ks = 0; ks < 4; ++ks) {
      asm volatile("ds_read_b64_tr_b16 %0,%1 offset:%c2" : "=&v"(lo[ks]) : "v"(vb), "i"(d0 * 4096 + ks * 1024) : "memory");
      asm volatile("ds_read_b64_tr_b16 %0,%1 offset:%c2" : "=&v"(hi[ks]) : "v"(vb), "i"(d0 * 4096 + ks * 1024 + 512) : "memory"); }
    asm volatile("s_waitcnt lgkmcnt(0)" ::: "memory"); SBAR();
#define PK(k) (bf16x8){lo[k][0], lo[k][1], lo[k][2], lo[k][3], hi[k][0], hi[k][1], hi[k][2], hi[k][3]}
    o[d0] = MFMA32(pa0, PK(0), o[d0]); o[d0] = MFMA32(pa1, PK(1), o[d0]); o[d0] = MFMA32(pa2, PK(2), o[d0]); o[d0] = MFMA32(pa3, PK(3), o[d0]);
#undef PK
  }
}

template <int MODE, int THRL>
__device__ __forceinline__ void attn_unit(const Prm& P, int b, int h, int qb, LAS char* shm, int wid) {
  int lane; asm volatile("v_mbcnt_lo_u32_b32 %0, -1, 0\n\tv_mbcnt_hi_u32_b32 %0, -1, %0" : "=v"(lane));
  const int r32 = lane & 31, hi = lane >> 5;
  const int kvh = h >> 2;
  const long rowbase = (long)b * SEQ; const int q0 = qb * QB;
  const int NT = MODE == 0 ? 4 * qb + 4 : (qb >= 2 ? 12 : 4 * qb + 4);
  const int t_lo = 4 * qb + 4 - NT;
  const bool lowband = (MODE == 1) && (NT == 12);
  const float NEG = MODE == 0 ? -INFINITY : -1024.f;
  const bf16_t* Qw = (const bf16_t*)(P.ws + WS_Q) + (rowbase + q0 + wid * QBLK) * QP + h * 64;
  const bf16_t* Kh = (const bf16_t*)(P.ws + (MODE == 0 ? WS_KS : WS_KW)) + (rowbase + (long)t_lo * KVBLK) * KP + kvh * 64;
  const bf16_t* Vh = Kh + 128;
  const unsigned lds0 = (unsigned)(uintptr_t)shm;
  LAS float* wsf = (LAS float*)(shm + LDS_WS + wid * WSB);
  LAS unsigned* selp = (LAS unsigned*)(shm + LDS_WS + wid * WSB + 256) + r32;
  const unsigned ksoff = (unsigned)(lane * KP + wid * 8) * 2u;
  const unsigned vsoff = (unsigned)((16 * (wid & 3) + (lane >> 2)) * KP + (wid >> 2) * 32 + (lane & 3) * 8) * 2u;
  const unsigned kdst = lds0 + LDS_K + wid * 1024, vdst = lds0 + LDS_V + wid * 1024;
#define DMA_K(t, slot) glds16(Kh + (long)(t) * KVBLK * KP, ksoff, (unsigned)__builtin_amdgcn_readfirstlane(kdst + (slot)))
#define DMA_V(t, slot) glds16(Vh + (long)(t) * KVBLK * KP, vsoff, (unsigned)__builtin_amdgcn_readfirstlane(vdst + (slot)))
  const int vb0 = (int)(lds0 + LDS_V) + ((lane >> 4) & 1) * 32 + (lane & 3) * 8 + (4 * hi + ((lane & 15) >> 2)) * 64;
  bf16x8 kf[8];
  const lds_cptr shm3 = (lds_cptr)shm; const lds_cptr kp0 = shm3 + LDS_K + hi * 1024 + r32 * 16; const lds_cptr vp0 = shm3 + LDS_V + ((lane >> 4) & 1) * 32 + (lane & 3) * 8 + (4 * hi + ((lane & 15) >> 2)) * 64;
  DMA_K(0, 0); DMA_V(0, 0); DMA_K(1, SLOTB);
  bf16x8 qr[4];
#pragma unroll
  for (int d0 = 0; d0 < 4; ++d0) qr[d0] = *(const bf16x8*)(&Qw[(long)r32 * QP + d0 * 16 + hi * 8]);
  if (MODE == 0 && hi == 0) { const u32x4 selm = *(const u32x4*)((const unsigned*)(P.ws + WS_SELM) + ((rowbase + q0 + wid * QBLK + r32) * 2 + kvh) * 4);
    selp[0] = selm.x; selp[32] = selm.y; selp[64] = selm.z; selp[96] = selm.w; }
  float mhat = 0.f, l_reg = 0.f; f32x16 o[2]; o[0] = f32x16{}; o[1] = f32x16{}; f32x16 negm = f32x16{}; asm volatile("" : "+v"(negm));
  const int qrel = wid * QBLK + r32;
#define CMASK(P0, P1, t) do { int jb_ = (t) - (NT - 4); if (jb_ >= 0) cmask(P0, P1, jb_, qrel, hi, NEG); if (lowband && (t) < 4) lmask(P0, P1, (t), qrel, hi, NEG); } while (0)
#define NEGSET(t) do { if (MODE == 0) { const int t_ = (t); const unsigned w_ = selp[(t_ >> 5) * 32]; \
    const float cv_ = ((w_ >> (t_ & 31)) & 1u) ? -mhat : -INFINITY; _Pragma("unroll") for (int r = 0; r < 16; ++r) negm[r] = cv_; asm volatile("" : "+v"(negm)); } } while (0)
  bool resc = false;
#define START(P0, P1) do { const float rm = rowmax(P0, P1); resc = false; \
    { const float dl = rm; mhat = fadd_s(mhat, dl); \
      _Pragma("unroll") for (int r = 0; r < 16; ++r) { P0[r] = fsub_s(P0[r], dl); P1[r] = fsub_s(P1[r], dl); } \
      _Pragma("unroll") for (int r = 0; r < 16; ++r) negm[r] = -mhat; asm volatile("" : "+v"(negm)); } \
    _Pragma("unroll") for (int r = 0; r < 16; ++r) P0[r] = __builtin_amdgcn_exp2f(P0[r]); } while (0)
#define RESC() do { if (resc) { asm volatile("s_waitcnt lgkmcnt(0)" ::: "memory"); \
      _Pragma("unroll") for (int d_ = 0; d_ < 2; ++d_) _Pragma("unroll") for (int r = 0; r < 16; ++r) o[d_][r] *= wsf[crow(r, hi)]; } } while (0)
  f32x16 pA0, pA1, pB0, pB1;
  int sl_prev = 0, sl_cur = 0, sl_next = SLOTB;
#define ROT() do { sl_prev = sl_cur; sl_cur = sl_next; sl_next = (sl_next == (NSLOT - 1) * SLOTB) ? 0 : sl_next + SLOTB; } while (0)
  DMA_K(2, 2 * SLOTB);
  WAIT_BAR(3);
  {
    const lds_cptr kb = shm3 + LDS_K + hi * 1024 + r32 * 16;
#pragma unroll
    for (int d0 = 0; d0 < 4; ++d0) {
      const bf16x8 b0 = *(const LAS bf16x8*)(kb + d0 * 2048), b1 = *(const LAS bf16x8*)(kb + d0 * 2048 + 512);
      if (d0 == 0) { pA0 = MFMA32(b0, qr[0], negm); pA1 = MFMA32(b1, qr[0], negm); }
      else { pA0 = MFMA32(b0, qr[d0], pA0); pA1 = MFMA32(b1, qr[d0], pA1); } }
  }
  asm volatile("s_nop 15\n\ts_nop 7" : "+v"(pA0), "+v"(pA1)); CMASK(pA0, pA1, 0);
  START(pA0, pA1);
#pragma unroll
  for (int r = 0; r < 16; ++r) pA1[r] = __builtin_amdgcn_exp2f(pA1[r]);
  WAIT_BAR(0);
  DMA_K(3, 0); DMA_V(1, SLOTB);
  ROT();
  kload8(kf, kp0 + sl_cur);
  WAIT_BAR(2);
  s16x4 vlo[8], vhi[8]; u32x4 pw0, pw1, pw2, pw3;
#define PKW(P, B) cvtpk_s(P[B], P[B + 1])
#define PAF(k) __builtin_bit_cast(bf16x8, pw##k)
#define VFR(i) (bf16x8){vlo[i][0], vlo[i][1], vlo[i][2], vlo[i][3], vhi[i][0], vhi[i][1], vhi[i][2], vhi[i][3]}
#define PIN(x) asm volatile("" : "+v"(x))
#define MX3(a, b, c) __builtin_fmaxf(__builtin_fmaxf((a), (b)), (c))
#define GAPA(MF, A0, A1, A2, A3, W0, W1, PW) do { MF; sacc += A0; sacc += A1; sacc += A2; sacc += A3; PIN(sacc); W0; W1; PIN(PW); SBAR(); } while (0)
#define EX(v) __builtin_amdgcn_exp2f(v)
#define GAPB(MF, X, B) do { MF; X[B] = EX(X[B]); X[B + 1] = EX(X[B + 1]); X[B + 2] = EX(X[B + 2]); X[B + 3] = EX(X[B + 3]); PIN(X); SBAR(); } while (0)
#define VRD(i) do { vlo[i] = vtr(vp_ + (((i) >> 2) * 4096 + ((i) & 3) * 1024)); vhi[i] = vtr(vp_ + (((i) >> 2) * 4096 + ((i) & 3) * 1024 + 512)); } while (0)
#define KRD(G, j) do { if (G) { kload2(kf, kp0 + sl_next, j); SBAR(); } } while (0)
#define STEP(C0, C1, P0, P1, t, GK, GV, GL) do { SBAR(); \
    NEGSET(t); \
    const lds_cptr vp_ = vp0 + sl_prev; \
    VRD(0); SBAR(); float sacc = (P0[0] + P0[1]); \
    GAPA(C0 = MFMA32(kf[0], qr[0], negm), P0[2], P0[3], P0[4], P0[5],     pw0[0] = PKW(P0, 0), pw0[1] = PKW(P0, 2), pw0); \
    VRD(4); SBAR(); GAPA(C1 = MFMA32(kf[1], qr[0], negm), P0[6], P0[7], P0[8], P0[9],     pw0[2] = PKW(P0, 4), pw0[3] = PKW(P0, 6), pw0); \
    VRD(1); SBAR(); GAPA(C0 = MFMA32(kf[2], qr[1], C0),   P0[10], P0[11], P0[12], P0[13], pw1[0] = PKW(P0, 8), pw1[1] = PKW(P0, 10), pw1); \
    VRD(5); SBAR(); GAPA(C1 = MFMA32(kf[3], qr[1], C1),   P0[14], P0[15], P1[0], P1[1],   pw1[2] = PKW(P0, 12), pw1[3] = PKW(P0, 14), pw1); \
    VRD(2); SBAR(); GAPA(C0 = MFMA32(kf[4], qr[2], C0),   P1[2], P1[3], P1[4], P1[5],     pw2[0] = PKW(P1, 0), pw2[1] = PKW(P1, 2), pw2); \
    VRD(6); SBAR(); GAPA(C1 = MFMA32(kf[5], qr[2], C1),   P1[6], P1[7], P1[8], P1[9],     pw2[2] = PKW(P1, 4), pw2[3] = PKW(P1, 6), pw2); \
    VRD(3); SBAR(); GAPA(C0 = MFMA32(kf[6], qr[3], C0),   P1[10], P1[11], P1[12], P1[13], pw3[0] = PKW(P1, 8), pw3[1] = PKW(P1, 10), pw3); \
    VRD(7); SBAR(); GAPA(C1 = MFMA32(kf[7], qr[3], C1),   P1[14], P1[15], 0.f, 0.f,       pw3[2] = PKW(P1, 12), pw3[3] = PKW(P1, 14), pw3); \
    l_reg += sacc; \
    if (GK) { DMA_K((t) + 3, sl_cur); } if (GV) { DMA_V((t) + 1, sl_next); } \
    CMASK(C0, C1, t); \
    { float a = MX3(C0[0], C0[1], C1[0]), b_ = MX3(C0[2], C0[3], C1[1]); a = MX3(a, C1[2], C1[3]); \
      _Pragma("unroll") for (int r = 4; r < 16; r += 4) { a = MX3(a, C0[r], C0[r + 1]); b_ = MX3(b_, C0[r + 2], C0[r + 3]); a = MX3(a, C1[r], C1[r + 1]); b_ = MX3(b_, C1[r + 2], C1[r + 3]); } \
      float rm = __builtin_fmaxf(a, b_); { auto rr = __builtin_amdgcn_permlane32_swap(__float_as_uint(rm), __float_as_uint(rm), false, false); rm = __builtin_fmaxf(__uint_as_float(rr[0]), __uint_as_float(rr[1])); } \
      resc = false; \
      if (__builtin_expect(__any(rm > (float)THRL), 0)) { const float dl = __builtin_fmaxf(rm, 0.f); mhat += dl; \
        _Pragma("unroll") for (int r = 0; r < 16; ++r) { C0[r] -= dl; C1[r] -= dl; } \
        _Pragma("unroll") for (int r = 0; r < 16; ++r) negm[r] = -mhat; asm volatile("" : "+v"(negm)); \
        const float f = __builtin_amdgcn_exp2f(-dl); l_reg *= f; if (hi == 0) wsf[r32] = f; resc = true; } } \
    SBAR(); \
    GAPB(o[0] = MFMA32(PAF(0), VFR(0), o[0]), C0, 0); \
    GAPB(o[1] = MFMA32(PAF(0), VFR(4), o[1]), C0, 4); \
    KRD(GL, 0); GAPB(o[0] = MFMA32(PAF(1), VFR(1), o[0]), C0, 8); \
    KRD(GL, 1); GAPB(o[1] = MFMA32(PAF(1), VFR(5), o[1]), C0, 12); \
    KRD(GL, 2); GAPB(o[0] = MFMA32(PAF(2), VFR(2), o[0]), C1, 0); \
    KRD(GL, 3); GAPB(o[1] = MFMA32(PAF(2), VFR(6), o[1]), C1, 4); \
    GAPB(o[0] = MFMA32(PAF(3), VFR(3), o[0]), C1, 8); \
    GAPB(o[1] = MFMA32(PAF(3), VFR(7), o[1]), C1, 12); \
    } while (0)
  int t = 1;
#undef CMASK
#define CMASK(P0, P1, t) do { if (lowband && (t) < 4) lmask(P0, P1, (t), qrel, hi, NEG); } while (0)
  for (; t + 5 < NT; t += 2) {
    STEP(pB0, pB1, pA0, pA1, t, true, true, true);     WAIT_BAR(2); RESC(); ROT();
    STEP(pA0, pA1, pB0, pB1, t + 1, true, true, true); WAIT_BAR(2); RESC(); ROT();
  }
#undef CMASK
#define CMASK(P0, P1, t) do { int jb_ = (t) - (NT - 4); if (jb_ >= 0) cmask(P0, P1, jb_, qrel, hi, NEG); if (lowband && (t) < 4) lmask(P0, P1, (t), qrel, hi, NEG); } while (0)
#define ENDW(tt) do { if ((tt) + 3 < NT) { WAIT_BAR(2); } else if ((tt) + 2 < NT) { WAIT_BAR(1); } else { WAIT_BAR(0); } } while (0)
  for (; t + 1 < NT; t += 2) {
    STEP(pB0, pB1, pA0, pA1, t, (t + 3 < NT), (t + 1 < NT), (t + 1 < NT));         ENDW(t);     RESC(); ROT();
    STEP(pA0, pA1, pB0, pB1, t + 1, (t + 4 < NT), (t + 2 < NT), (t + 2 < NT));     ENDW(t + 1); RESC(); ROT();
  }
  STEP(pB0, pB1, pA0, pA1, NT - 1, false, false, false); RESC();
  { float sacc = pB0[0] + pB0[1];
#pragma unroll
    for (int r = 2; r < 16; ++r) sacc += pB0[r];
#pragma unroll
    for (int r = 0; r < 16; ++r) sacc += pB1[r];
    l_reg += sacc;
    pw0 = (u32x4){PKW(pB0, 0), PKW(pB0, 2), PKW(pB0, 4), PKW(pB0, 6)}; pw1 = (u32x4){PKW(pB0, 8), PKW(pB0, 10), PKW(pB0, 12), PKW(pB0, 14)};
    pw2 = (u32x4){PKW(pB1, 0), PKW(pB1, 2), PKW(pB1, 4), PKW(pB1, 6)}; pw3 = (u32x4){PKW(pB1, 8), PKW(pB1, 10), PKW(pB1, 12), PKW(pB1, 14)};
    SBAR(); pv(o, vb0 + sl_cur, PAF(0), PAF(1), PAF(2), PAF(3)); }
#undef PKW
#undef PAF
#undef VFR
#undef PIN
#undef MX3
#undef GAPA
#undef GAPB
#undef EX
#undef VRD
#undef KRD
#undef STEP
#undef ENDW
  { auto rr = __builtin_amdgcn_permlane32_swap(__float_as_uint(l_reg), __float_as_uint(l_reg), false, false); l_reg = __uint_as_float(rr[0]) + __uint_as_float(rr[1]); }
  const long row0 = rowbase + q0 + wid * QBLK;
  if (hi == 0) { const float gte = ((const float*)(P.ws + WS_G))[(row0 + r32) * 24 + h * 3 + (MODE == 0 ? 1 : 2)]; wsf[32 + r32] = l_reg > 0.f ? gte * __builtin_amdgcn_rcpf(l_reg) : 0.f; }
  asm volatile("s_waitcnt lgkmcnt(0)" ::: "memory");
  float rli[16];
#pragma unroll
  for (int r = 0; r < 16; ++r) rli[r] = wsf[32 + crow(r, hi)];
  { LAS bf16_t* stg = (LAS bf16_t*)(shm + (MODE == 0 ? LDS_OS2 : LDS_OST)) + wid * 2048;
#pragma unroll
    for (int r = 0; r < 16; ++r) { const int orow = crow(r, hi);
#pragma unroll
      for (int d0 = 0; d0 < 2; ++d0) stg[orow * 64 + d0 * 32 + r32] = (bf16_t)f2bf(o[d0][r] * rli[r]); }
    asm volatile("s_waitcnt lgkmcnt(0)" ::: "memory");
    if (MODE == 1) {
      const LAS bf16_t* stg2 = (const LAS bf16_t*)(shm + LDS_OS2) + wid * 2048;
      const bf16_t* ocp = (const bf16_t*)(P.ws + WS_OC) + row0 * 512 + h * 64;
      const bf16_t* bgp = (const bf16_t*)(P.ws + WS_BG) + row0 * 512 + h * 64;
      bf16_t* hp = (bf16_t*)(P.ws + WS_H2) + row0 * 1024 + 512 + h * 64;
      int lane_e = lane; asm volatile("" : "+v"(lane_e));
#pragma unroll
      for (int i = 0; i < 4; ++i) { const int row = i * 8 + (lane_e >> 3), ch = lane_e & 7;
        const u32x4 a = *(const LAS u32x4*)(stg + row * 64 + ch * 8), s2 = *(const LAS u32x4*)(stg2 + row * 64 + ch * 8);
        const u32x4 oc = *(const u32x4*)(ocp + (long)row * 512 + ch * 8), bg = *(const u32x4*)(bgp + (long)row * 512 + ch * 8);
        u32x4 w;
        w.x = pk2((bflo(a.x) + bflo(s2.x) + bflo(oc.x)) * bflo(bg.x), (bfhi(a.x) + bfhi(s2.x) + bfhi(oc.x)) * bfhi(bg.x));
        w.y = pk2((bflo(a.y) + bflo(s2.y) + bflo(oc.y)) * bflo(bg.y), (bfhi(a.y) + bfhi(s2.y) + bfhi(oc.y)) * bfhi(bg.y));
        w.z = pk2((bflo(a.z) + bflo(s2.z) + bflo(oc.z)) * bflo(bg.z), (bfhi(a.z) + bfhi(s2.z) + bfhi(oc.z)) * bfhi(bg.z));
        w.w = pk2((bflo(a.w) + bflo(s2.w) + bflo(oc.w)) * bflo(bg.w), (bfhi(a.w) + bfhi(s2.w) + bfhi(oc.w)) * bfhi(bg.w));
        *(u32x4*)(hp + (long)row * 1024 + ch * 8) = w; }
    }
  }
  asm volatile("s_waitcnt vmcnt(0) lgkmcnt(0)\n\ts_barrier" ::: "memory");
#undef DMA_K
#undef DMA_V
#undef CMASK
#undef NEGSET
#undef START
#undef RESC
#undef ROT
}
#undef SBAR
#undef WAIT_BAR
}

__device__ __forceinline__ void phase_attn(const Prm& P, Ctx& C) {
    for (int task = C.bid; task < 256; task += C.G) sample_attn_task(P, C, task);
    __syncthreads();
    const bool bal = (C.G == 256);
    const int vcu = (C.bid & 7) * 32 + (C.bid >> 3), s = vcu & 7;
#pragma unroll 1
    for (int i = 0;; ++i) {
        int bh, qb;
        if (bal) { if (i >= 4) break; bh = vcu >> 3; qb = (i == 0) ? s : (i == 1) ? 15 - s : (i == 2) ? 16 + s : 31 - s; }
        else { const int u = i * C.G + C.bid; if (u >= 1024) break; bh = u >> 5; qb = u & 31; }
        at2::attn_unit<0, 8>(P, bh >> 3, bh & 7, qb, (LAS char*)C.lds, C.wave);
        at2::attn_unit<1, 8>(P, bh >> 3, bh & 7, qb, (LAS char*)C.lds, C.wave);
    }
}

constexpr int NPHASE = 12;
__global__ void __launch_bounds__(NTHR, 2) fwd(Prm P) {
    extern __shared__ __attribute__((aligned(16))) unsigned char lds_raw[];
    Ctx C; C.lds = (LAS unsigned char*)lds_raw; C.tid = threadIdx.x; C.lane = C.tid & 63; C.wave = __builtin_amdgcn_readfirstlane(C.tid >> 6); C.G = gridDim.x; C.bid = blockIdx.x;
#define FRESH() do { int l_; asm volatile("v_mbcnt_lo_u32_b32 %0, -1, 0\n\tv_mbcnt_hi_u32_b32 %0, -1, %0" : "=v"(l_)); C.lane = l_; C.tid = C.wave * 64 + l_; } while (0)
    volatile LAS unsigned* MISC = (volatile LAS unsigned*)(C.lds + MISC_OFF);
    if (C.tid < 32) MISC[C.tid] = 0u;
    __syncthreads();
    unsigned char* ws = P.ws;
    unsigned* ctl = (unsigned*)(ws + WS_CTL);
    XcdBarrier bar; bar.bar = ctl + CW_BAR; bar.x = 0; bar.st = nullptr;
    const int lo = P.ph_lo, hi = P.ph_hi;
    if (hi - lo > 1) bar = xcd_barrier_post(ctl + CW_BAR, MISC + 8);
#define IN(k) (lo <= (k) && (k) < hi)
#define SEAM(k) do { if (IN(k) && IN((k) + 1)) xcd_barrier(bar); } while (0)

    if (IN(0)) { FRESH(); phase_prologue(P, C); } SEAM(0);
    if (IN(1)) { FRESH();
        pg8::Gemm g{(const bf16_t*)(ws + WS_XA), (const bf16_t*)(ws + WS_W1T), 1024, 1024, 1024, 0};
        pg8::StaticOrder S; S.init(MA, N1, C.G, C.bid);
        Epi1 E{(bf16_t*)(ws + WS_U), (bf16_t*)(ws + WS_AG), (bf16_t*)(ws + WS_Q), (bf16_t*)(ws + WS_KS), (bf16_t*)(ws + WS_KW), (bf16_t*)(ws + WS_BG), (float*)(ws + WS_G), P.out};
        pg8::gemm_phase<Epi1, pg8::StaticOrder>(C.lds, g, S, E, C.tid);
    } SEAM(1);
    if (IN(2)) { FRESH(); phase_conv(P, C); } SEAM(2);
    if (IN(3)) { FRESH(); phase_cmp(P, C); } SEAM(3);
    if (IN(4)) { FRESH(); phase_attn(P, C); } SEAM(4);
    if (IN(5)) { FRESH();
        pg8::Gemm g{(const bf16_t*)(ws + WS_H2), (const bf16_t*)(ws + WS_W2T), 1024, 1024, 1024, 0};
        pg8::StaticOrder S; S.init(MA, 1024, C.G, C.bid);
        EpiF32 E{(float*)(ws + WS_DP), 1024};
        pg8::gemm_phase<EpiF32, pg8::StaticOrder>(C.lds, g, S, E, C.tid);
    } SEAM(5);
    if (IN(6)) { FRESH(); phase_ln<0>(P, C); } SEAM(6);
    if (IN(7)) { FRESH();
        pg8::Gemm g{(const bf16_t*)(ws + WS_X1A), (const bf16_t*)(ws + WS_W3T), 1024, 1024, 1024, 0};
        pg8::StaticOrder S; S.init(MA, 2048, C.G, C.bid);
        Epi3 E{(bf16_t*)(ws + WS_V), (bf16_t*)(ws + WS_GT), P.out};
        pg8::gemm_phase<Epi3, pg8::StaticOrder>(C.lds, g, S, E, C.tid);
    } SEAM(7);
    if (IN(8)) { FRESH(); phase_pool(P, C); } SEAM(8);
    if (IN(9)) { FRESH();
        pg8::Gemm g{(const bf16_t*)(ws + WS_DM), (const bf16_t*)(ws + WS_W4T), 1024, 256, 256, 256};
        pg8::StaticOrder S; S.init(MA, 1024, C.G, C.bid);
        Epi4 E{(const bf16_t*)(ws + WS_GT), P.pool_scale, (bf16_t*)(ws + WS_MX)};
        pg8::gemm_phase<Epi4, pg8::StaticOrder>(C.lds, g, S, E, C.tid);
    } SEAM(9);
    if (IN(10)) { FRESH();
        pg8::Gemm g{(const bf16_t*)(ws + WS_MX), (const bf16_t*)(ws + WS_W5T), 1024, 1024, 1024, 0};
        pg8::StaticOrder S; S.init(MA, 1024, C.G, C.bid);
        EpiF32 E{(float*)(ws + WS_DP2), 1024};
        pg8::gemm_phase<EpiF32, pg8::StaticOrder>(C.lds, g, S, E, C.tid);
    } SEAM(10);
    if (IN(11)) { FRESH(); phase_ln<1>(P, C); }
#undef IN
#undef FRESH
#undef SEAM
}

extern "C" void kernel_launch(void* const* d_in, const int* in_sizes, int n_in, void* d_out, int out_size, void* d_ws, size_t ws_size, hipStream_t stream) {
    static int grid = 0;
    if (grid == 0) {
        if (n_in != 21 || (size_t)out_size != O_TOTAL || ws_size < WS_END) { fprintf(stderr, "kernel_launch: unexpected sizes n_in %d out %d ws %zu\n", n_in, out_size, ws_size); grid = -1; return; }
        int dev = 0, cus = 0, per_cu = 0;
        if (hipGetDevice(&dev) != hipSuccess || hipDeviceGetAttribute(&cus, hipDeviceAttributeMultiprocessorCount, dev) != hipSuccess) { grid = -1; return; }
        if (hipFuncSetAttribute((const void*)fwd, hipFuncAttributeMaxDynamicSharedMemorySize, LDS_BYTES) != hipSuccess) { fprintf(stderr, "kernel_launch: hipFuncSetAttribute failed\n"); grid = -1; return; }
        if (hipOccupancyMaxActiveBlocksPerMultiprocessor(&per_cu, (const void*)fwd, NTHR, LDS_BYTES) != hipSuccess || per_cu < 1) fprintf(stderr, "kernel_launch: occupancy query says %d\n", per_cu);
        (void)hipGetLastError();
        grid = cus;
    }
    if (grid < 0) return;
    (void)hipMemsetAsync((char*)d_ws + WS_CTL, 0, CTL_ZERO_BYTES, stream);
    Prm p{};
    p.x_prompt = (const float*)d_in[0]; p.x_sample = (const float*)d_in[1]; p.cache_c = (const float*)d_in[2]; p.cache_s = (const float*)d_in[3];
    p.state_win = (const float*)d_in[4]; p.state_conv = (const float*)d_in[5]; p.state_pool = (const float*)d_in[6]; p.page_table = (const int*)d_in[7];
    p.w_in_even = (const float*)d_in[8]; p.w_cmp = (const float*)d_in[9]; p.conv_w = (const float*)d_in[10]; p.conv_b = (const float*)d_in[11];
    p.conv_ln_g = (const float*)d_in[12]; p.conv_ln_b = (const float*)d_in[13]; p.w_out_even = (const float*)d_in[14]; p.w_in_odd = (const float*)d_in[15];
    p.w_grp = (const float*)d_in[16]; p.pool_scale = (const float*)d_in[17]; p.w_out_odd = (const float*)d_in[18]; p.ln_g = (const float*)d_in[19]; p.ln_b = (const float*)d_in[20];
    p.out = (float*)d_out; p.ws = (unsigned char*)d_ws;
#if N_LAUNCH_MODE == 1
    p.ph_lo = 0; p.ph_hi = NPHASE;
    hipLaunchKernelGGL(fwd, dim3(grid), dim3(NTHR), LDS_BYTES, stream, p);
#else
    for (int ph = 0; ph < NPHASE; ++ph) { p.ph_lo = ph; p.ph_hi = ph + 1; hipLaunchKernelGGL(fwd, dim3(grid), dim3(NTHR), LDS_BYTES, stream, p); }
#endif
}
```

Before: 2.044 ms.

## Stage compressed K/V in LDS for cmp attention, use sliding-sum pooling, move sample cmp

The prompt compressed-attention phase now loads each (batch, kv-head) compressed K/V block into LDS once per workgroup, with V transposed. Tasks then read MFMA operands from LDS instead of strided global gathers, and top-k selection is done in registers using DPP and permlane reductions. The pooling phase replaces the per-token window re-summation with a running sum over runs of 32 tokens. The sample-group compressed attention moves into the conv phase, split across waves with LDS atomics. A REPEAT_MASK macro is also added for timing individual phases; it is off by default.

```diff
diff --git a/kernel.hip b/kernel.hip
--- a/kernel.hip
+++ b/kernel.hip
@@ -6,6 +6,9 @@
 #define N_LAUNCH_MODE 1
 #endif
 
+#ifndef REPEAT_MASK
+#define REPEAT_MASK 0
+#endif
 #define LAS __attribute__((address_space(3)))
 #define GAS __attribute__((address_space(1)))
 typedef unsigned short bf16_t;
@@ -35,7 +38,7 @@
 constexpr int CW_BAR = 4096;
 
 constexpr int NWAVES = 8, NTHR = 512;
-constexpr int LDS_BYTES = 147456, RING_BYTES = 131072, MISC_OFF = RING_BYTES + 320;
+constexpr int LDS_BYTES = 147456, RING_BYTES = 131072, MISC_OFF = LDS_BYTES - 256;
 
 struct Prm {
     const float *x_prompt, *x_sample, *cache_c, *cache_s, *state_win, *state_conv, *state_pool;
@@ -487,23 +490,6 @@
     }
     __syncthreads();
 }
-__device__ __forceinline__ void phase_conv(const Prm& P, Ctx& C) {
-    LAS float* wl = (LAS float*)(C.lds + 73728);
-    load_wcmp(P, C, wl);
-    __syncthreads();
-    for (int un = C.bid; un < 1024 + DB; un += C.G) {
-        if (un < 1024) conv_body<32, false>(P, C, un >> 8, (un & 255) * 32);
-        else conv_body<4, true>(P, C, un - 1024, 0);
-    }
-    const int gw = C.bid * NWAVES + C.wave, NGW = C.G * NWAVES;
-    bf16_t* KC = (bf16_t*)(P.ws + WS_KC);
-    for (int tk = gw; tk < NBATCH * 64; tk += NGW) {
-        const int b = tk >> 6, p = tk & 63;
-        RowsFlat rp{P.out + O_KC + (size_t)b * SEQ * 256};
-        compress_task(rp, SEQ, p, wl, KC + (size_t)b * 512 * 256, 511, C.lane);
-        if (p == 63) *(u32x2*)(KC + ((size_t)b * 512 + 511) * 256 + 4 * C.lane) = (u32x2){0u, 0u};
-    }
-}
 
 template <int LAYER>
 __device__ __forceinline__ void phase_ln(const Prm& P, Ctx& C) {
@@ -527,28 +513,43 @@
     }
 }
 
+__device__ __forceinline__ void acc8(float (&s)[8], const u32x4 x, float sg) {
+    s[0] += sg * bflo(x.x); s[1] += sg * bfhi(x.x); s[2] += sg * bflo(x.y); s[3] += sg * bfhi(x.y); s[4] += sg * bflo(x.z); s[5] += sg * bfhi(x.z); s[6] += sg * bflo(x.w); s[7] += sg * bfhi(x.w);
+}
 __device__ __forceinline__ void phase_pool(const Prm& P, Ctx& C) {
     const bf16_t* V = (const bf16_t*)(P.ws + WS_V); bf16_t* D = (bf16_t*)(P.ws + WS_DM);
     const int gt = C.bid * NTHR + C.tid, NGT = C.G * NTHR;
-    for (int i = gt; i < MR * 128; i += NGT) {
-        const int row = i >> 7, c0 = (i & 127) * 8, w = 2 << (c0 >> 8);
+    constexpr int RUN = 32;
+    for (int i = gt; i < (MP / RUN) * 128; i += NGT) {
+        const int c0 = (i & 127) * 8, row0 = (i >> 7) * RUN, w = 2 << (c0 >> 8), t0 = row0 & (SEQ - 1);
+        const bf16_t* vp = V + (size_t)row0 * 1024 + c0;
         float s[8];
 #pragma unroll
         for (int e = 0; e < 8; ++e) s[e] = 0.f;
-        float cnt;
-        if (row < MP) {
-            const int t = row & (SEQ - 1); const int nk = t + 1 < w ? t + 1 : w; cnt = (float)nk;
-            for (int k = 0; k < nk; ++k) { const u32x4 x = *(const u32x4*)(V + (size_t)(row - k) * 1024 + c0);
-                s[0] += bflo(x.x); s[1] += bfhi(x.x); s[2] += bflo(x.y); s[3] += bfhi(x.y); s[4] += bflo(x.z); s[5] += bfhi(x.z); s[6] += bflo(x.w); s[7] += bfhi(x.w); }
-        } else {
-            const int b = (row - MP) >> 2, ts = (row - MP) & 3; cnt = (float)w;
-            for (int k = 0; k < w; ++k) { const int e = 15 + ts - k;
-                if (e >= 15) { const u32x4 x = *(const u32x4*)(V + (size_t)(MP + 4 * b + e - 15) * 1024 + c0);
-                    s[0] += bflo(x.x); s[1] += bfhi(x.x); s[2] += bflo(x.y); s[3] += bfhi(x.y); s[4] += bflo(x.z); s[5] += bfhi(x.z); s[6] += bflo(x.w); s[7] += bfhi(x.w); }
-                else { const float* sp = P.state_pool + ((size_t)b * 15 + e) * 1024 + c0; const f32x4 a = *(const f32x4*)sp, d = *(const f32x4*)(sp + 4);
-                    s[0] += a[0]; s[1] += a[1]; s[2] += a[2]; s[3] += a[3]; s[4] += d[0]; s[5] += d[1]; s[6] += d[2]; s[7] += d[3]; } }
+        for (int k = 1; k < w; ++k) if (t0 - k >= 0) acc8(s, *(const u32x4*)(vp - (size_t)k * 1024), 1.f);
+#pragma unroll 4
+        for (int j = 0; j < RUN; ++j) {
+            const int t = t0 + j;
+            const u32x4 x = *(const u32x4*)(vp + (size_t)j * 1024);
+            acc8(s, x, 1.f);
+            const float inv = 1.f / (float)(t + 1 < w ? t + 1 : w);
+            u32x4 o; o.x = pk2(s[0] * inv - bflo(x.x), s[1] * inv - bfhi(x.x)); o.y = pk2(s[2] * inv - bflo(x.y), s[3] * inv - bfhi(x.y));
+            o.z = pk2(s[4] * inv - bflo(x.z), s[5] * inv - bfhi(x.z)); o.w = pk2(s[6] * inv - bflo(x.w), s[7] * inv - bfhi(x.w));
+            *(u32x4*)(D + (size_t)(row0 + j) * 1024 + c0) = o;
+            if (t - w + 1 >= 0) acc8(s, *(const u32x4*)(vp + (size_t)(j - w + 1) * 1024), -1.f);
         }
-        const u32x4 x = *(const u32x4*)(V + (size_t)row * 1024 + c0); const float inv = 1.f / cnt;
+    }
+    for (int i = gt; i < MS * 128; i += NGT) {
+        const int row = MP + (i >> 7), c0 = (i & 127) * 8, w = 2 << (c0 >> 8);
+        const int b = (row - MP) >> 2, ts = (row - MP) & 3;
+        float s[8];
+#pragma unroll
+        for (int e = 0; e < 8; ++e) s[e] = 0.f;
+        for (int k = 0; k < w; ++k) { const int e = 15 + ts - k;
+            if (e >= 15) acc8(s, *(const u32x4*)(V + (size_t)(MP + 4 * b + e - 15) * 1024 + c0), 1.f);
+            else { const float* sp = P.state_pool + ((size_t)b * 15 + e) * 1024 + c0; const f32x4 a = *(const f32x4*)sp, d = *(const f32x4*)(sp + 4);
+                s[0] += a[0]; s[1] += a[1]; s[2] += a[2]; s[3] += a[3]; s[4] += d[0]; s[5] += d[1]; s[6] += d[2]; s[7] += d[3]; } }
+        const u32x4 x = *(const u32x4*)(V + (size_t)row * 1024 + c0); const float inv = 1.f / (float)w;
         u32x4 o; o.x = pk2(s[0] * inv - bflo(x.x), s[1] * inv - bfhi(x.x)); o.y = pk2(s[2] * inv - bflo(x.y), s[3] * inv - bfhi(x.y));
         o.z = pk2(s[4] * inv - bflo(x.z), s[5] * inv - bfhi(x.z)); o.w = pk2(s[6] * inv - bflo(x.w), s[7] * inv - bfhi(x.w));
         *(u32x4*)(D + (size_t)row * 1024 + c0) = o;
@@ -560,6 +561,13 @@
     u32x4 w; w.x = pk2(p[base + 0], p[base + 1]); w.y = pk2(p[base + 2], p[base + 3]); w.z = pk2(p[base + 4], p[base + 5]); w.w = pk2(p[base + 6], p[base + 7]);
     return __builtin_bit_cast(bf16x8, w);
 }
+
+__device__ __forceinline__ int dpp_x1(int x) { return __builtin_amdgcn_update_dpp(0, x, 0xB1, 0xF, 0xF, true); }
+__device__ __forceinline__ int dpp_x2(int x) { return __builtin_amdgcn_update_dpp(0, x, 0x4E, 0xF, 0xF, true); }
+__device__ __forceinline__ float quad_sum(float v) { v += __int_as_float(dpp_x1(__float_as_int(v))); v += __int_as_float(dpp_x2(__float_as_int(v))); return v; }
+__device__ __forceinline__ int quad_isum(int v) { v += dpp_x1(v); v += dpp_x2(v); return v; }
+__device__ __forceinline__ int half_isum(int v) { auto rr = __builtin_amdgcn_permlane32_swap((unsigned)v, (unsigned)v, false, false); return (int)(rr[0] + rr[1]); }
+__device__ __forceinline__ unsigned half_or(unsigned v) { auto rr = __builtin_amdgcn_permlane32_swap(v, v, false, false); return rr[0] | rr[1]; }
 
 template <int NBL>
 __device__ __forceinline__ unsigned topk_select(const LAS float* sc  , int sub, int cur) {
@@ -570,6 +578,7 @@
         if (j == 0 || j == cur || (j == cur - 1 && cur >= 1)) forced |= 1u << e; }
     const int nf = cur == 0 ? 1 : (cur == 1 ? 2 : 3), kk = 16 - nf, ncand = cur - 2 > 0 ? cur - 2 : 0;
     unsigned prefix = 0u;
+#pragma unroll 1
     for (int bit = 30; bit >= 0; --bit) {
         const unsigned trial = prefix | (1u << bit); int cnt = 0;
 #pragma unroll
@@ -590,94 +599,220 @@
     return sel | forced;
 }
 
-template <bool SMP>
-__device__ __forceinline__ void cmp_wave_task(const Prm& P, int task, LAS float* sc, int lane) {
-    constexpr int NBLK = SMP ? 256 : 128, NBL = NBLK / 8;
+constexpr int CK_VS = 1032, CK_K = 0, CK_V = 65536, CK_END = CK_V + 64 * CK_VS;
+static_assert(CK_END <= MISC_OFF, "cmp LDS");
+__device__ __forceinline__ void cmp_fill_lds(const Prm& P, Ctx& C, int b, int kvh) {
+    const bf16_t* src = (const bf16_t*)(P.ws + WS_KC) + (size_t)b * 512 * 256 + kvh * 64;
+#pragma unroll
+    for (int it = 0; it < 8; ++it) {
+        const int idx = it * NTHR + C.tid, k = idx >> 3, c = idx & 7;
+        *(LAS u32x4*)(C.lds + CK_K + c * 8192 + k * 16) = *(const u32x4*)(src + (size_t)k * 256 + 8 * c);
+    }
+#pragma unroll
+    for (int it = 0; it < 8; ++it) {
+        const int idx = it * NTHR + C.tid, k = idx >> 3, c = idx & 7;
+        const u32x4 v = *(const u32x4*)(src + 128 + (size_t)k * 256 + 8 * c);
+        LAS bf16_t* d = (LAS bf16_t*)(C.lds + CK_V + (8 * c) * CK_VS) + k;
+        const unsigned w[4] = {v.x, v.y, v.z, v.w};
+#pragma unroll
+        for (int e = 0; e < 4; ++e) { d[(2 * e) * (CK_VS / 2)] = (bf16_t)(w[e] & 0xffffu); d[(2 * e + 1) * (CK_VS / 2)] = (bf16_t)(w[e] >> 16); }
+    }
+}
+__device__ __forceinline__ void cmp_task_lds(const Prm& P, Ctx& C, int b, int kvh, int tg) {
+    int lane; asm volatile("v_mbcnt_lo_u32_b32 %0, -1, 0\n\tv_mbcnt_hi_u32_b32 %0, -1, %0" : "=v"(lane));
     const int q = lane & 31, hi = lane >> 5, slot = q >> 2, g = q & 3;
-    int b, kvh, tg = 0;
-    if (SMP) { b = task >> 1; kvh = task & 1; } else { const int bk = task >> 10; tg = task & 1023; b = bk >> 1; kvh = bk & 1; }
-    const int tok = SMP ? (slot < 3 ? slot : 3) : 8 * tg + slot;
-    const size_t row = SMP ? (size_t)(MP + 4 * b + tok) : (size_t)b * SEQ + tok;
-    const int head = 4 * kvh + g;
-    const int nvq = SMP ? 1023 : (tok >= 31 ? ((tok - 31) >> 4) + 1 : 0);
-    const int tlast = 8 * tg + 7;
-    const int nvmax = SMP ? 1023 : (tlast >= 31 ? ((tlast - 31) >> 4) + 1 : 0);
-    const int ntile = (nvmax + 31) >> 5;
-    const bf16_t* Kb = SMP ? (const bf16_t*)(P.ws + WS_KCS) + (size_t)b * 1024 * 256 + kvh * 64 : (const bf16_t*)(P.ws + WS_KC) + (size_t)b * 512 * 256 + kvh * 64;
-    const bf16_t* Vb = Kb + 128;
+    const int tok = 8 * tg + slot, head = 4 * kvh + g;
+    const size_t row = (size_t)b * SEQ + tok;
+    const int nvq = tok >= 31 ? ((tok - 31) >> 4) + 1 : 0;
+    const int tlast = 8 * tg + 7, nvmax = tlast >= 31 ? ((tlast - 31) >> 4) + 1 : 0, ntile = (nvmax + 31) >> 5;
     const bf16_t* Qp = (const bf16_t*)(P.ws + WS_Q) + row * 512 + head * 64 + 8 * hi;
     bf16x8 qf[4];
 #pragma unroll
     for (int s = 0; s < 4; ++s) qf[s] = *(const bf16x8*)(Qp + 16 * s);
+    const LAS unsigned char* kb = C.lds + CK_K + hi * 8192 + q * 16;
+    const LAS unsigned char* vb = C.lds + CK_V + q * CK_VS + 8 * hi;
     float m = NEGB, l = 0.f;
     for (int tile = 0; tile < ntile; ++tile) {
-        const bf16_t* kp = Kb + (size_t)(32 * tile + q) * 256 + 8 * hi;
+        f32x16 S = {};
+#pragma unroll
+        for (int s = 0; s < 4; ++s) S = MFMA32(*(const LAS bf16x8*)(kb + s * 16384 + tile * 512), qf[s], S);
+        float tmax = NEGB;
+#pragma unroll
+        for (int r = 0; r < 16; ++r) { const bool valid = (32 * tile + crow(r, hi)) < nvq; S[r] = valid ? S[r] : NEGB; tmax = fmaxf(tmax, S[r]); }
+        const float mn = fmaxf(m, tmax); float ps = 0.f;
+#pragma unroll
+        for (int r = 0; r < 16; ++r) ps += (S[r] > -1e29f) ? ex2(S[r] - mn) : 0.f;
+        l = l * ex2(m - mn) + ps; m = mn;
+    }
+    { const float mo = __shfl_xor(m, 32), lo = __shfl_xor(l, 32); const float M = fmaxf(m, mo); l = l * ex2(m - M) + lo * ex2(mo - M); m = M; }
+    const float invl = l > 0.f ? 1.f / l : 0.f;
+    f32x16 o[2]; o[0] = f32x16{}; o[1] = f32x16{};
+    float scr[4][4];
+#pragma unroll
+    for (int a = 0; a < 4; ++a)
+#pragma unroll
+        for (int i = 0; i < 4; ++i) scr[a][i] = 0.f;
+#pragma unroll 1
+    for (int k4 = 0; k4 < 4; ++k4) {
+        float cur4[4] = {0.f, 0.f, 0.f, 0.f};
+#pragma unroll
+        for (int tt = 0; tt < 4; ++tt) {
+            const int tile = 4 * k4 + tt;
+            if (tile < ntile) {
+                f32x16 S = {};
+#pragma unroll
+                for (int s = 0; s < 4; ++s) S = MFMA32(*(const LAS bf16x8*)(kb + s * 16384 + tile * 512), qf[s], S);
+#pragma unroll
+                for (int r = 0; r < 16; ++r) { const bool valid = (32 * tile + crow(r, hi)) < nvq; S[r] = valid ? ex2(S[r] - m) * invl : 0.f; }
+#pragma unroll
+                for (int i = 0; i < 4; ++i) { const float v = quad_sum(S[4 * i] + S[4 * i + 1] + S[4 * i + 2]); if (g == tt) cur4[i] = v; }
+                bf16x8 pf[2]; pf[0] = pack8(S, 0); pf[1] = pack8(S, 8);
+#pragma unroll
+                for (int dblk = 0; dblk < 2; ++dblk)
+#pragma unroll
+                    for (int ks = 0; ks < 2; ++ks) {
+                        const LAS unsigned char* vp = vb + dblk * 32 * CK_VS + (32 * tile + 16 * ks) * 2;
+                        const s16x4 lo = *(const LAS s16x4*)vp, hh = *(const LAS s16x4*)(vp + 16);
+                        o[dblk] = MFMA32(((bf16x8){lo[0], lo[1], lo[2], lo[3], hh[0], hh[1], hh[2], hh[3]}), pf[ks], o[dblk]);
+                    }
+            }
+        }
+#pragma unroll
+        for (int i = 0; i < 4; ++i) { scr[0][i] = scr[1][i]; scr[1][i] = scr[2][i]; scr[2][i] = scr[3][i]; scr[3][i] = cur4[i]; }
+    }
+    {
+        const float gate = ((const float*)(P.ws + WS_G))[row * 24 + head * 3 + 0];
+        bf16_t* op = (bf16_t*)(P.ws + WS_OC) + row * 512 + head * 64;
+#pragma unroll
+        for (int dblk = 0; dblk < 2; ++dblk)
+#pragma unroll
+            for (int i = 0; i < 4; ++i) { u32x2 w; w.x = pk2(o[dblk][4 * i] * gate, o[dblk][4 * i + 1] * gate); w.y = pk2(o[dblk][4 * i + 2] * gate, o[dblk][4 * i + 3] * gate);
+                *(u32x2*)(op + 32 * dblk + 8 * i + 4 * hi) = w; }
+    }
+    {
+        const int cur = tok >> 6;
+        const int nf = cur == 0 ? 1 : (cur == 1 ? 2 : 3), kk = 16 - nf, ncand = cur - 2 > 0 ? cur - 2 : 0;
+        unsigned v[16]; unsigned candm = 0u, forced = 0u;
+#pragma unroll
+        for (int a = 0; a < 4; ++a)
+#pragma unroll
+            for (int i = 0; i < 4; ++i) { const int j = 32 * a + 8 * g + 2 * i + hi, e = 4 * a + i; const bool cand = (j >= 1) && (j <= cur - 2);
+                v[e] = cand ? __float_as_uint(scr[a][i]) : 0u; if (cand) candm |= 1u << e; if (j == 0 || j == cur || (j == cur - 1 && cur >= 1)) forced |= 1u << e; }
+        unsigned prefix = 0u;
+#pragma unroll 1
+        for (int bit = 30; bit >= 0; --bit) {
+            const unsigned trial = prefix | (1u << bit); int cnt = 0;
+#pragma unroll
+            for (int e = 0; e < 16; ++e) cnt += (v[e] >= trial) ? 1 : 0;
+            cnt = half_isum(quad_isum(cnt));
+            if (cnt >= kk) prefix = trial;
+        }
+        unsigned gt = 0u, eq = 0u;
+#pragma unroll
+        for (int e = 0; e < 16; ++e) { if ((candm >> e) & 1u) { if (v[e] > prefix) gt |= 1u << e; else if (v[e] == prefix) eq |= 1u << e; } }
+        const int ngt = half_isum(quad_isum(__popc(gt)));
+        const int eqc = __popc(eq); int before = 0; const int myrank = 2 * g + hi;
+#pragma unroll
+        for (int r = 0; r < 8; ++r) { const int c = __shfl(eqc, (lane & 28) + (r >> 1) + 32 * (r & 1)); if (r < myrank) before += c; }
+        int take = (kk - ngt) - before; take = take < 0 ? 0 : (take > eqc ? eqc : take);
+        unsigned seleq = 0u, tmp = eq;
+        for (int i = 0; i < take; ++i) { const unsigned low = tmp & (0u - tmp); seleq |= low; tmp ^= low; }
+        const unsigned sel = ((ncand <= kk) ? candm : (gt | seleq)) | forced;
+        u32x4 mk;
+#pragma unroll
+        for (int a = 0; a < 4; ++a) { unsigned w = 0u;
+#pragma unroll
+            for (int i = 0; i < 4; ++i) if ((sel >> (4 * a + i)) & 1u) w |= 1u << (8 * g + 2 * i + hi);
+            w |= (unsigned)dpp_x1((int)w); w |= (unsigned)dpp_x2((int)w); mk[a] = half_or(w); }
+        if (g == 0 && hi == 0) *(u32x4*)((unsigned*)(P.ws + WS_SELM) + (row * 2 + kvh) * 4) = mk;
+    }
+}
+__device__ __forceinline__ void cmp_task_sample(const Prm& P, Ctx& C, int task) {
+    const int lane = C.lane, q = lane & 31, hi = lane >> 5, slot = q >> 2, g = q & 3, b = task >> 1, kvh = task & 1;
+    LAS float* sc = (LAS float*)C.lds;
+    LAS float* oacc = (LAS float*)(C.lds + 8192);
+    LAS float* ml = (LAS float*)(C.lds + 16384);
+    const int tok = slot < 3 ? slot : 3, head = 4 * kvh + g; const size_t row = (size_t)(MP + 4 * b + tok);
+    const bf16_t* Kb = (const bf16_t*)(P.ws + WS_KCS) + (size_t)b * 1024 * 256 + kvh * 64; const bf16_t* Vb = Kb + 128;
+    const bf16_t* Qp = (const bf16_t*)(P.ws + WS_Q) + row * 512 + head * 64 + 8 * hi;
+    bf16x8 qf[4];
+#pragma unroll
+    for (int s = 0; s < 4; ++s) qf[s] = *(const bf16x8*)(Qp + 16 * s);
+    for (int i = C.tid; i < 4096; i += NTHR) sc[i] = 0.f;
+    float m = NEGB, l = 0.f;
+#pragma unroll 1
+    for (int tt = 0; tt < 4; ++tt) { const int tile = C.wave + 8 * tt; const bf16_t* kp = Kb + (size_t)(32 * tile + q) * 256 + 8 * hi;
         f32x16 S = {};
 #pragma unroll
         for (int s = 0; s < 4; ++s) S = MFMA32(*(const bf16x8*)(kp + 16 * s), qf[s], S);
         float tmax = NEGB;
 #pragma unroll
-        for (int r = 0; r < 16; ++r) { const bool valid = (32 * tile + crow(r, hi)) < nvq; S[r] = valid ? S[r] : NEGB; tmax = fmaxf(tmax, S[r]); }
+        for (int r = 0; r < 16; ++r) { const bool valid = (32 * tile + crow(r, hi)) < 1023; S[r] = valid ? S[r] : NEGB; tmax = fmaxf(tmax, S[r]); }
         const float mn = fmaxf(m, tmax); float ps = 0.f;
 #pragma unroll
         for (int r = 0; r < 16; ++r) ps += (S[r] > -1e29f) ? ex2(S[r] - mn) : 0.f;
-        l = l * ex2(m - mn) + ps; m = mn;
-    }
+        l = l * ex2(m - mn) + ps; m = mn; }
     { const float mo = __shfl_xor(m, 32), lo = __shfl_xor(l, 32); const float M = fmaxf(m, mo); l = l * ex2(m - M) + lo * ex2(mo - M); m = M; }
-    const float invl = l > 0.f ? 1.f / l : 0.f;
-    for (int i = lane; i < 8 * NBLK; i += 64) sc[i] = 0.f;
-    LDS_WAIT();
+    if (hi == 0) { ml[(C.wave * 32 + q) * 2] = m; ml[(C.wave * 32 + q) * 2 + 1] = l; }
+    __syncthreads();
+    float M = NEGB;
+#pragma unroll
+    for (int w = 0; w < 8; ++w) M = fmaxf(M, ml[(w * 32 + q) * 2]);
+    float L = 0.f;
+#pragma unroll
+    for (int w = 0; w < 8; ++w) L += ml[(w * 32 + q) * 2 + 1] * ex2(ml[(w * 32 + q) * 2] - M);
+    const float invl = L > 0.f ? 1.f / L : 0.f;
     f32x16 o[2]; o[0] = f32x16{}; o[1] = f32x16{};
-    for (int tile = 0; tile < ntile; ++tile) {
-        const bf16_t* kp = Kb + (size_t)(32 * tile + q) * 256 + 8 * hi;
+#pragma unroll 1
+    for (int tt = 0; tt < 4; ++tt) { const int tile = C.wave + 8 * tt; const bf16_t* kp = Kb + (size_t)(32 * tile + q) * 256 + 8 * hi;
         f32x16 S = {};
 #pragma unroll
         for (int s = 0; s < 4; ++s) S = MFMA32(*(const bf16x8*)(kp + 16 * s), qf[s], S);
 #pragma unroll
-        for (int r = 0; r < 16; ++r) { const bool valid = (32 * tile + crow(r, hi)) < nvq; S[r] = valid ? ex2(S[r] - m) * invl : 0.f; }
-#pragma unroll
-        for (int i = 0; i < 4; ++i) { float v = S[4 * i] + S[4 * i + 1] + S[4 * i + 2]; v += __shfl_xor(v, 1); v += __shfl_xor(v, 2); if (g == 0) sc[slot * NBLK + 8 * tile + 2 * i + hi] = v; }
+        for (int r = 0; r < 16; ++r) { const bool valid = (32 * tile + crow(r, hi)) < 1023; S[r] = valid ? ex2(S[r] - M) * invl : 0.f; }
+#pragma unroll
+        for (int i = 0; i < 4; ++i) { float v = S[4 * i] + S[4 * i + 1] + S[4 * i + 2]; v += __shfl_xor(v, 1); v += __shfl_xor(v, 2); if (g == 0) sc[slot * 256 + 8 * tile + 2 * i + hi] = v; }
         bf16x8 pf[2]; pf[0] = pack8(S, 0); pf[1] = pack8(S, 8);
+        const bf16_t* vrow = Vb + (size_t)(32 * tile + 4 * hi) * 256 + q;
 #pragma unroll
         for (int dblk = 0; dblk < 2; ++dblk)
 #pragma unroll
-            for (int ks = 0; ks < 2; ++ks) {
-                bf16x8 vf;
-#pragma unroll
-                for (int e = 0; e < 8; ++e) vf[e] = (short)Vb[(size_t)(32 * tile + 16 * ks + 8 * (e >> 2) + 4 * hi + (e & 3)) * 256 + 32 * dblk + q];
-                o[dblk] = MFMA32(vf, pf[ks], o[dblk]);
-            }
-    }
-    if (!SMP || slot < 4) {
-        const float gate = ((const float*)(P.ws + WS_G))[row * 24 + head * 3 + 0];
-        bf16_t* op = (bf16_t*)(P.ws + WS_OC) + row * 512 + head * 64;
-#pragma unroll
-        for (int dblk = 0; dblk < 2; ++dblk)
-#pragma unroll
-            for (int i = 0; i < 4; ++i) { u32x2 w; w.x = pk2(o[dblk][4 * i] * gate, o[dblk][4 * i + 1] * gate); w.y = pk2(o[dblk][4 * i + 2] * gate, o[dblk][4 * i + 3] * gate);
-                *(u32x2*)(op + 32 * dblk + 8 * i + 4 * hi) = w; }
-    }
-    LDS_WAIT();
-    {
+            for (int ks = 0; ks < 2; ++ks) { bf16x8 vf;
+#pragma unroll
+                for (int e = 0; e < 8; ++e) vf[e] = (short)vrow[(16 * ks + 8 * (e >> 2) + (e & 3)) * 256 + 32 * dblk];
+                o[dblk] = MFMA32(vf, pf[ks], o[dblk]); } }
+#pragma unroll
+    for (int dblk = 0; dblk < 2; ++dblk)
+#pragma unroll
+        for (int r = 0; r < 16; ++r) atomicAdd((float*)(oacc + (dblk * 16 + r) * 64 + lane), o[dblk][r]);
+    __syncthreads();
+    if (C.wave == 0) {
+        if (slot < 4) { const float gate = ((const float*)(P.ws + WS_G))[row * 24 + head * 3 + 0]; bf16_t* op = (bf16_t*)(P.ws + WS_OC) + row * 512 + head * 64;
+#pragma unroll
+            for (int dblk = 0; dblk < 2; ++dblk)
+#pragma unroll
+                for (int i = 0; i < 4; ++i) { const LAS float* a = oacc + (dblk * 16 + 4 * i) * 64 + lane; u32x2 w; w.x = pk2(a[0] * gate, a[64] * gate); w.y = pk2(a[128] * gate, a[192] * gate);
+                    *(u32x2*)(op + 32 * dblk + 8 * i + 4 * hi) = w; } }
         const int slot2 = lane >> 3, sub = lane & 7;
-        const int tok2 = SMP ? (slot2 < 3 ? slot2 : 3) : 8 * tg + slot2;
-        const int cur = SMP ? 256 : tok2 >> 6;
-        unsigned bits = topk_select<NBL>(sc + slot2 * NBLK, sub, cur);
-        if (SMP) { if (slot2 < 4) ((unsigned*)(P.ws + WS_SELMS))[((size_t)(4 * b + slot2) * 2 + kvh) * 8 + sub] = bits; }
-        else { bits = (sub & 1) ? bits << 16 : bits; bits |= __shfl_xor(bits, 1);
-            if (!(sub & 1)) ((unsigned*)(P.ws + WS_SELM))[(((size_t)b * SEQ + tok2) * 2 + kvh) * 4 + (sub >> 1)] = bits; }
-    }
-    LDS_WAIT();
+        const unsigned bits = topk_select<32>(sc + slot2 * 256, sub, 256);
+        if (slot2 < 4) ((unsigned*)(P.ws + WS_SELMS))[((size_t)(4 * b + slot2) * 2 + kvh) * 8 + sub] = bits;
+    }
+    __syncthreads();
 }
 __device__ __forceinline__ void phase_cmp(const Prm& P, Ctx& C) {
-    LAS float* sc = (LAS float*)(C.lds + C.wave * 8192);
-    const int gw = C.bid * NWAVES + C.wave, NGW = C.G * NWAVES;
-    int it = 0;
-    for (int task = gw; task < 8192; task += NGW, ++it) {
-        const int tg = task & 1023; const int t2 = (task & ~1023) | ((it & 1) ? 1023 - tg : tg);
-        cmp_wave_task<false>(P, t2, sc, C.lane);
-    }
-    if (gw < 64) cmp_wave_task<true>(P, gw, sc, C.lane);
+    const int npw = C.G >> 3;
+    if ((C.G & 7) == 0) {
+        const int pr = C.bid & 7, j = C.bid >> 3, b = pr >> 1, kvh = pr & 1;
+        cmp_fill_lds(P, C, b, kvh);
+        __syncthreads();
+        for (int i = C.wave; i * npw < 1024; i += NWAVES) {
+            const int tg = i * npw + ((i & 1) ? npw - 1 - j : j);
+            if (tg < 1024) cmp_task_lds(P, C, b, kvh, tg);
+        }
+    } else {
+        for (int pr = 0; pr < 8; ++pr) { __syncthreads(); cmp_fill_lds(P, C, pr >> 1, pr & 1); __syncthreads();
+            for (int tg = C.bid * NWAVES + C.wave; tg < 1024; tg += C.G * NWAVES) cmp_task_lds(P, C, pr >> 1, pr & 1, tg); }
+    }
 }
 
 __device__ __forceinline__ void sample_attn_task(const Prm& P, Ctx& C, int task) {
@@ -739,6 +874,28 @@
         float v = bf2f(((const bf16_t*)(P.ws + WS_OC))[row * 512 + head * 64 + d]) + G[1] * res[gq * 64 + d] + G[2] * res[(4 + gq) * 64 + d];
         v *= bf2f(((const bf16_t*)(P.ws + WS_BG))[row * 512 + head * 64 + d]);
         ((bf16_t*)(P.ws + WS_H2))[row * 1024 + 512 + head * 64 + d] = (bf16_t)f2bf(v); }
+}
+
+__device__ __forceinline__ void phase_conv(const Prm& P, Ctx& C) {
+    LAS float* wl = (LAS float*)(C.lds + 73728);
+    load_wcmp(P, C, wl);
+    __syncthreads();
+    for (int un = C.bid; un < 1024 + DB; un += C.G) {
+        if (un < 1024) conv_body<32, false>(P, C, un >> 8, (un & 255) * 32);
+        else conv_body<4, true>(P, C, un - 1024, 0);
+    }
+    const int g0 = C.G >= 64 ? 32 : 0, ng = C.G >= 64 ? 32 : C.G;
+    bf16_t* KC = (bf16_t*)(P.ws + WS_KC);
+    if (C.bid >= g0 && C.bid < g0 + ng)
+        for (int tk = (C.bid - g0) * NWAVES + C.wave; tk < NBATCH * 64; tk += ng * NWAVES) {
+            const int b = tk >> 6, p = tk & 63;
+            RowsFlat rp{P.out + O_KC + (size_t)b * SEQ * 256};
+            compress_task(rp, SEQ, p, wl, KC + (size_t)b * 512 * 256, 511, C.lane);
+            if (p == 63) *(u32x2*)(KC + ((size_t)b * 512 + 511) * 256 + 4 * C.lane) = (u32x2){0u, 0u};
+        }
+    __syncthreads();
+    const int s0 = C.G >= 128 ? C.G - 64 : 0, nsw = C.G >= 128 ? 64 : C.G;
+    if (C.bid >= s0) for (int task = C.bid - s0; task < 64; task += nsw) cmp_task_sample(P, C, task);
 }
 
 namespace at2 {
@@ -1019,47 +1176,49 @@
     const int lo = P.ph_lo, hi = P.ph_hi;
     if (hi - lo > 1) bar = xcd_barrier_post(ctl + CW_BAR, MISC + 8);
 #define IN(k) (lo <= (k) && (k) < hi)
+#define REP(k) _Pragma("unroll") for (int rep_ = 0; rep_ < 1 + ((REPEAT_MASK >> (k)) & 1); ++rep_)
 #define SEAM(k) do { if (IN(k) && IN((k) + 1)) xcd_barrier(bar); } while (0)
 
-    if (IN(0)) { FRESH(); phase_prologue(P, C); } SEAM(0);
-    if (IN(1)) { FRESH();
+    if (IN(0)) REP(0) { FRESH(); phase_prologue(P, C); } SEAM(0);
+    if (IN(1)) REP(1) { FRESH();
         pg8::Gemm g{(const bf16_t*)(ws + WS_XA), (const bf16_t*)(ws + WS_W1T), 1024, 1024, 1024, 0};
         pg8::StaticOrder S; S.init(MA, N1, C.G, C.bid);
         Epi1 E{(bf16_t*)(ws + WS_U), (bf16_t*)(ws + WS_AG), (bf16_t*)(ws + WS_Q), (bf16_t*)(ws + WS_KS), (bf16_t*)(ws + WS_KW), (bf16_t*)(ws + WS_BG), (float*)(ws + WS_G), P.out};
         pg8::gemm_phase<Epi1, pg8::StaticOrder>(C.lds, g, S, E, C.tid);
     } SEAM(1);
-    if (IN(2)) { FRESH(); phase_conv(P, C); } SEAM(2);
-    if (IN(3)) { FRESH(); phase_cmp(P, C); } SEAM(3);
-    if (IN(4)) { FRESH(); phase_attn(P, C); } SEAM(4);
-    if (IN(5)) { FRESH();
+    if (IN(2)) REP(2) { FRESH(); phase_conv(P, C); } SEAM(2);
+    if (IN(3)) REP(3) { FRESH(); phase_cmp(P, C); } SEAM(3);
+    if (IN(4)) REP(4) { FRESH(); phase_attn(P, C); } SEAM(4);
+    if (IN(5)) REP(5) { FRESH();
         pg8::Gemm g{(const bf16_t*)(ws + WS_H2), (const bf16_t*)(ws + WS_W2T), 1024, 1024, 1024, 0};
         pg8::StaticOrder S; S.init(MA, 1024, C.G, C.bid);
         EpiF32 E{(float*)(ws + WS_DP), 1024};
         pg8::gemm_phase<EpiF32, pg8::StaticOrder>(C.lds, g, S, E, C.tid);
     } SEAM(5);
-    if (IN(6)) { FRESH(); phase_ln<0>(P, C); } SEAM(6);
-    if (IN(7)) { FRESH();
+    if (IN(6)) REP(6) { FRESH(); phase_ln<0>(P, C); } SEAM(6);
+    if (IN(7)) REP(7) { FRESH();
         pg8::Gemm g{(const bf16_t*)(ws + WS_X1A), (const bf16_t*)(ws + WS_W3T), 1024, 1024, 1024, 0};
         pg8::StaticOrder S; S.init(MA, 2048, C.G, C.bid);
         Epi3 E{(bf16_t*)(ws + WS_V), (bf16_t*)(ws + WS_GT), P.out};
         pg8::gemm_phase<Epi3, pg8::StaticOrder>(C.lds, g, S, E, C.tid);
     } SEAM(7);
-    if (IN(8)) { FRESH(); phase_pool(P, C); } SEAM(8);
-    if (IN(9)) { FRESH();
+    if (IN(8)) REP(8) { FRESH(); phase_pool(P, C); } SEAM(8);
+    if (IN(9)) REP(9) { FRESH();
         pg8::Gemm g{(const bf16_t*)(ws + WS_DM), (const bf16_t*)(ws + WS_W4T), 1024, 256, 256, 256};
         pg8::StaticOrder S; S.init(MA, 1024, C.G, C.bid);
         Epi4 E{(const bf16_t*)(ws + WS_GT), P.pool_scale, (bf16_t*)(ws + WS_MX)};
         pg8::gemm_phase<Epi4, pg8::StaticOrder>(C.lds, g, S, E, C.tid);
     } SEAM(9);
-    if (IN(10)) { FRESH();
+    if (IN(10)) REP(10) { FRESH();
         pg8::Gemm g{(const bf16_t*)(ws + WS_MX), (const bf16_t*)(ws + WS_W5T), 1024, 1024, 1024, 0};
         pg8::StaticOrder S; S.init(MA, 1024, C.G, C.bid);
         EpiF32 E{(float*)(ws + WS_DP2), 1024};
         pg8::gemm_phase<EpiF32, pg8::StaticOrder>(C.lds, g, S, E, C.tid);
     } SEAM(10);
-    if (IN(11)) { FRESH(); phase_ln<1>(P, C); }
+    if (IN(11)) REP(11) { FRESH(); phase_ln<1>(P, C); }
 #undef IN
 #undef FRESH
+#undef REP
 #undef SEAM
 }
 
```

Measured after the change: 1.770 ms. 1.15x faster.
